# Kernel optimization log

Measured on AMD Instinct MI355X. Metric: run time of the kernel, lower is better.

Reference implementation:

```python
"""One inference step of a hybrid autoregressive decoder trunk (DEPTH layers) for two request groups sharing the same weights.

Per layer:
  h = adaLN(RMSNorm(x), c)
  P = h @ w_in  (single combined input projection; columns split into RWKV-7 columns, pooling columns, branch-gate columns)
  branch A: RWKV-7 time mixing (token shift, data-dependent decay, vector-valued delta-rule state update, per-head group norm, bonus, output gate)
  branch B: causal multi-scale pooling (windows 2/4/8/16 on four channel groups, cumulative-sum form, minus the token, per-group linear map, per-channel scale)
  merge: sigmoid(gate_A) * (A @ w_br_rwkv) + sigmoid(gate_B) * (B @ w_br_pool), then @ w_out; residual add with adaLN gate
  channel mixer: adaLN(RMSNorm(x)) -> squared-ReLU MLP (4*D_MODEL), residual add with adaLN gate
Final RMSNorm.

Inputs:
  x_prompt (BATCH, SEQ, D_MODEL), x_sample (DEC_BATCH, DEC_SEQ, D_MODEL)
  state_shift (DEPTH, DEC_BATCH, RWKV_COLS): last projected RWKV-7 row (token-shift buffer)
  state_pool  (DEPTH, DEC_BATCH, POOL_BUF, POOL_WIDTH): last 15 pooling-input rows
  state_wkv   (DEPTH, DEC_BATCH, N_HEADS, HEAD_SIZE, HEAD_SIZE): RWKV-7 matrix state [value, key]
  c_prompt (BATCH, D_MODEL), c_sample (DEC_BATCH, D_MODEL): conditioning vectors
  followed by the weights.
Output tuple:
  (y_prompt (BATCH, SEQ, D_MODEL), y_sample (DEC_BATCH, DEC_SEQ, D_MODEL),
   new_shift_prompt (DEPTH, BATCH, RWKV_COLS), new_pool_prompt (DEPTH, BATCH, POOL_BUF, POOL_WIDTH),
   new_wkv_prompt (DEPTH, BATCH, N_HEADS, HEAD_SIZE, HEAD_SIZE),
   new_shift_sample (DEPTH, DEC_BATCH, RWKV_COLS), new_pool_sample (DEPTH, DEC_BATCH, POOL_BUF, POOL_WIDTH),
   new_wkv_sample (DEPTH, DEC_BATCH, N_HEADS, HEAD_SIZE, HEAD_SIZE))
"""
import jax, jax.numpy as jnp
from jax import lax

D_MODEL = 1024
BATCH = 8
SEQ = 2048
DEPTH = 4
DEC_BATCH = 128
DEC_SEQ = 8
PAST_LEN = 16384

MIX_WIDTH = D_MODEL // 2
HEAD_SIZE = 64
N_HEADS = MIX_WIDTH // HEAD_SIZE
D_DECAY_LORA = 64
D_AAA_LORA = 64
D_MV_LORA = 32
D_GATE_LORA = 128
POOL_WIDTH = D_MODEL // 2
POOL_WINDOWS = (2, 4, 8, 16)
N_POOL_GROUPS = len(POOL_WINDOWS)
POOL_GROUP = POOL_WIDTH // N_POOL_GROUPS
POOL_BUF = max(POOL_WINDOWS) - 1
D_FF = 4 * D_MODEL
N_BRANCHES = 2
RWKV_COLS = 3 * MIX_WIDTH + D_DECAY_LORA + D_AAA_LORA + D_GATE_LORA
IN_COLS = RWKV_COLS + POOL_WIDTH + N_BRANCHES * D_MODEL
RWKV_SPLITS = (MIX_WIDTH, 2 * MIX_WIDTH, 3 * MIX_WIDTH,
               3 * MIX_WIDTH + D_DECAY_LORA, 3 * MIX_WIDTH + D_DECAY_LORA + D_AAA_LORA)
NORM_EPS = 1e-6
GN_EPS = 64e-5


V_NAMES = ("v0", "v1", "v2")


def rms_norm(x, g):
    xf = x.astype(jnp.float32)
    y = xf * lax.rsqrt(jnp.mean(xf * xf, axis=-1, keepdims=True) + NORM_EPS)
    return (y * g.astype(jnp.float32)).astype(x.dtype)


def ada_mod(c, w, b):
    m = jax.nn.silu(c) @ w + b
    shift, scale, gate = jnp.split(m, 3, axis=-1)
    return shift[:, None], scale[:, None], gate[:, None]


def wkv7_scan(state0, r, decay, k, v, kk, a):
    def step(S, inp):
        r_t, w_t, k_t, v_t, kk_t, a_t = inp
        sa = jnp.einsum("bhvk,bhk->bhv", S, -kk_t)
        S = (S * w_t[:, :, None, :]
             + sa[..., None] * (kk_t * a_t)[:, :, None, :]
             + v_t[..., None] * k_t[:, :, None, :])
        y = jnp.einsum("bhvk,bhk->bhv", S, r_t)
        return S, y
    xs = tuple(jnp.moveaxis(t, 1, 0) for t in (r, decay, k, v, kk, a))
    S, ys = lax.scan(step, state0, xs)
    return jnp.moveaxis(ys, 0, 1), S


def rwkv7_branch(pr, shift_prev, wkv_prev, v_first, lp):
    B, T, _ = pr.shape
    f32 = jnp.float32
    pr_prev = jnp.concatenate([shift_prev[:, None, :].astype(pr.dtype), pr[:, :-1]], axis=1)
    xl = pr + (pr_prev - pr) * lp["mu_shift"]
    r, k, v, xw, xa, xg = jnp.split(xl, RWKV_SPLITS, axis=-1)
    w_logit = (lp["w0"] + jnp.tanh(xw) @ lp["w2"]).astype(f32)
    decay = jnp.exp(-jnp.exp(-jax.nn.softplus(-w_logit) - 0.5))
    a = jax.nn.sigmoid(lp["a0"] + xa @ lp["a2"])
    g = jax.nn.sigmoid(xg) @ lp["g2"]
    if v_first is None:
        v_first = v
    else:
        v = v + (v_first - v) * jax.nn.sigmoid(lp["v0"] + (v @ lp["v1"]) @ lp["v2"])
    heads = lambda t: t.reshape(B, T, N_HEADS, HEAD_SIZE).astype(f32)
    kk = heads(k * lp["k_k"])
    kk = kk * lax.rsqrt(jnp.sum(kk * kk, axis=-1, keepdims=True) + 1e-12)
    k = k * (1 + (a - 1) * lp["k_a"])
    rh, kh, vh, ah = heads(r), heads(k), heads(v), heads(a)
    y, wkv_new = wkv7_scan(wkv_prev.astype(f32), rh, heads(decay), kh, vh, kk, ah)
    mean = jnp.mean(y, axis=-1, keepdims=True)
    var = jnp.mean(jnp.square(y - mean), axis=-1, keepdims=True)
    y = ((y - mean) * lax.rsqrt(var + GN_EPS)).reshape(B, T, MIX_WIDTH)
    y = y * lp["ln_w"].astype(f32) + lp["ln_b"].astype(f32)
    bonus = jnp.sum(rh * kh * lp["r_k"].astype(f32), axis=-1, keepdims=True) * vh
    y = (y + bonus.reshape(B, T, MIX_WIDTH)).astype(pr.dtype) * g
    return y, pr[:, -1], wkv_new, v_first


def pool_branch(pp, pool_prev, pos0, lp):
    B, T, _ = pp.shape
    buf = jnp.concatenate([pool_prev.astype(pp.dtype), pp], axis=1)
    cs = jnp.pad(jnp.cumsum(buf.astype(jnp.float32), axis=1), ((0, 0), (1, 0), (0, 0)))
    pos = pos0 + jnp.arange(T, dtype=jnp.int32)
    hi = cs[:, POOL_BUF + 1:]
    means = []
    for gi, win in enumerate(POOL_WINDOWS):
        ch = slice(gi * POOL_GROUP, (gi + 1) * POOL_GROUP)
        lo = cs[:, POOL_BUF + 1 - win: POOL_BUF + 1 - win + T, ch]
        cnt = jnp.minimum(pos + 1, win).astype(jnp.float32)[None, :, None]
        means.append((hi[..., ch] - lo) / cnt)
    pooled = jnp.concatenate(means, axis=-1).astype(pp.dtype) - pp
    z = jnp.einsum("btgc,gcd->btgd", pooled.reshape(B, T, N_POOL_GROUPS, POOL_GROUP), lp["pool_w"])
    return z.reshape(B, T, POOL_WIDTH) * lp["pool_scale"], buf[:, -POOL_BUF:]


def trunk(x, c, shift0, pool0, wkv0, pos0, W):
    shifts, pools, wkvs = [], [], []
    v_first = None
    for l in range(DEPTH):
        lp = {name: arr[l] for name, arr in W.items() if name not in V_NAMES}
        if l > 0:
            lp.update({name: W[name][l - 1] for name in V_NAMES})
        sh, sc, gt = ada_mod(c, lp["w_ada_mix"], lp["b_ada_mix"])
        h = rms_norm(x, lp["norm_mix"]) * (1 + sc) + sh
        P = h @ lp["w_in"]
        pr, pp, pg = jnp.split(P, [RWKV_COLS, RWKV_COLS + POOL_WIDTH], axis=-1)
        o_r, s_shift, s_wkv, v_first = rwkv7_branch(pr, shift0[l], wkv0[l], v_first, lp)
        o_p, s_pool = pool_branch(pp, pool0[l], pos0, lp)
        g_r, g_p = jnp.split(jax.nn.sigmoid(pg), 2, axis=-1)
        merged = g_r * (o_r @ lp["w_br_rwkv"]) + g_p * (o_p @ lp["w_br_pool"])
        x = x + gt * (merged @ lp["w_out"])
        sh, sc, gt = ada_mod(c, lp["w_ada_mlp"], lp["b_ada_mlp"])
        h = rms_norm(x, lp["norm_mlp"]) * (1 + sc) + sh
        x = x + gt * (jnp.square(jax.nn.relu(h @ lp["w_ff1"])) @ lp["w_ff2"])
        shifts.append(s_shift)
        pools.append(s_pool)
        wkvs.append(s_wkv)
    y = rms_norm(x, W["norm_final"])
    return y, jnp.stack(shifts), jnp.stack(pools), jnp.stack(wkvs)


def setup_inputs(seed: int = 0) -> dict:
    key = jax.random.key(seed)
    ks = iter(jax.random.split(key, 48))
    nrm = lambda shape, s: jax.random.normal(next(ks), shape, jnp.float32) * s
    uni = lambda shape, lo, hi: jax.random.uniform(next(ks), shape, jnp.float32, lo, hi)
    L, D, M = DEPTH, D_MODEL, MIX_WIDTH
    return {
        "x_prompt": nrm((BATCH, SEQ, D), 1.0),
        "x_sample": nrm((DEC_BATCH, DEC_SEQ, D), 1.0),
        "state_shift": nrm((L, DEC_BATCH, RWKV_COLS), 1.0),
        "state_pool": nrm((L, DEC_BATCH, POOL_BUF, POOL_WIDTH), 1.0),
        "state_wkv": nrm((L, DEC_BATCH, N_HEADS, HEAD_SIZE, HEAD_SIZE), 0.3),
        "c_prompt": nrm((BATCH, D), 1.0),
        "c_sample": nrm((DEC_BATCH, D), 1.0),
        "w_ada_mix": nrm((L, D, 3 * D), 0.5 * D ** -0.5),
        "b_ada_mix": nrm((L, 3 * D), 0.02),
        "norm_mix": 1.0 + nrm((L, D), 0.1),
        "w_in": nrm((L, D, IN_COLS), D ** -0.5),
        "mu_shift": uni((L, RWKV_COLS), 0.0, 1.0),
        "w0": uni((L, M), -6.0, 0.0),
        "w2": nrm((L, D_DECAY_LORA, M), 0.1),
        "a0": nrm((L, M), 0.1),
        "a2": nrm((L, D_AAA_LORA, M), D_AAA_LORA ** -0.5),
        "g2": nrm((L, D_GATE_LORA, M), D_GATE_LORA ** -0.5),
        "v0": nrm((L - 1, M), 0.1),
        "v1": nrm((L - 1, M, D_MV_LORA), M ** -0.5),
        "v2": nrm((L - 1, D_MV_LORA, M), D_MV_LORA ** -0.5),
        "k_k": 0.85 + nrm((L, M), 0.05),
        "k_a": 1.0 + nrm((L, M), 0.1),
        "r_k": nrm((L, N_HEADS, HEAD_SIZE), 0.1),
        "ln_w": 1.0 + nrm((L, M), 0.1),
        "ln_b": nrm((L, M), 0.01),
        "pool_w": nrm((L, N_POOL_GROUPS, POOL_GROUP, POOL_GROUP), POOL_GROUP ** -0.5),
        "pool_scale": 1.0 + nrm((L, POOL_WIDTH), 0.1),
        "w_br_rwkv": nrm((L, M, D), M ** -0.5),
        "w_br_pool": nrm((L, POOL_WIDTH, D), POOL_WIDTH ** -0.5),
        "w_out": nrm((L, D, D), D ** -0.5),
        "w_ada_mlp": nrm((L, D, 3 * D), 0.5 * D ** -0.5),
        "b_ada_mlp": nrm((L, 3 * D), 0.02),
        "norm_mlp": 1.0 + nrm((L, D), 0.1),
        "w_ff1": nrm((L, D, D_FF), D ** -0.5),
        "w_ff2": nrm((L, D_FF, D), D_FF ** -0.5),
        "norm_final": 1.0 + nrm((D,), 0.1),
    }


def reference(x_prompt, x_sample, state_shift, state_pool, state_wkv, c_prompt, c_sample,
              w_ada_mix, b_ada_mix, norm_mix, w_in, mu_shift, w0, w2, a0, a2, g2, v0, v1, v2,
              k_k, k_a, r_k, ln_w, ln_b, pool_w, pool_scale, w_br_rwkv, w_br_pool, w_out,
              w_ada_mlp, b_ada_mlp, norm_mlp, w_ff1, w_ff2, norm_final):
    W = {
        "w_ada_mix": w_ada_mix, "b_ada_mix": b_ada_mix, "norm_mix": norm_mix, "w_in": w_in,
        "mu_shift": mu_shift, "w0": w0, "w2": w2, "a0": a0, "a2": a2, "g2": g2,
        "v0": v0, "v1": v1, "v2": v2, "k_k": k_k, "k_a": k_a, "r_k": r_k,
        "ln_w": ln_w, "ln_b": ln_b, "pool_w": pool_w, "pool_scale": pool_scale,
        "w_br_rwkv": w_br_rwkv, "w_br_pool": w_br_pool, "w_out": w_out,
        "w_ada_mlp": w_ada_mlp, "b_ada_mlp": b_ada_mlp, "norm_mlp": norm_mlp,
        "w_ff1": w_ff1, "w_ff2": w_ff2, "norm_final": norm_final,
    }
    Bp = x_prompt.shape[0]
    shift0 = jnp.zeros((DEPTH, Bp, RWKV_COLS), x_prompt.dtype)
    pool0 = jnp.zeros((DEPTH, Bp, POOL_BUF, POOL_WIDTH), x_prompt.dtype)
    wkv0 = jnp.zeros((DEPTH, Bp, N_HEADS, HEAD_SIZE, HEAD_SIZE), jnp.float32)
    y_prompt, shift_p, pool_p, wkv_p = trunk(x_prompt, c_prompt, shift0, pool0, wkv0, 0, W)
    y_sample, shift_s, pool_s, wkv_s = trunk(x_sample, c_sample, state_shift, state_pool,
                                             state_wkv, PAST_LEN, W)
    return (y_prompt, y_sample, shift_p, pool_p, wkv_p, shift_s, pool_s, wkv_s)
```

## Files before the change

kernel.hip:

```cpp
#include <hip/hip_runtime.h>
#include <cstdio>
#include <cstdint>

#ifndef PROBE_DUP
#define PROBE_DUP -1
#endif
#define DUPN(k) ((args.dup == (k)) ? 2 : 1)
#ifndef MK_ONE_LAUNCH
#define MK_ONE_LAUNCH 1
#endif

#define GAS __attribute__((address_space(1)))
#define LAS __attribute__((address_space(3)))
typedef unsigned short bf16;
typedef unsigned v4u __attribute__((ext_vector_type(4)));
typedef unsigned v2u __attribute__((ext_vector_type(2)));
typedef float f32x4 __attribute__((ext_vector_type(4)));
typedef float f32x2 __attribute__((ext_vector_type(2)));
typedef short bf16x8 __attribute__((ext_vector_type(8)));

constexpr int D = 1024, DEPTH = 4, NSEQ_P = 8, T_P = 2048, NSEQ_S = 128, T_S = 8;
constexpr int MP = NSEQ_P * T_P, MS = NSEQ_S * T_S, M = MP + MS;
constexpr int NSEQ = NSEQ_P + NSEQ_S;
constexpr int MIX = 512, HS = 64, NH = 8, POOLW = 512, PGRP = 128, PBUF = 15, DFF = 4096;
constexpr int RWKV_COLS = 1792, IN_COLS = 4352;
constexpr int C_R = 0, C_K = 512, C_V = 1024, C_XW = 1536, C_XA = 1600, C_XG = 1664, C_PP = 1792, C_GR = 2304, C_GP = 3328;
constexpr int MODW = 8 * 3072;
constexpr int NWAVES = 8, NTHR = 512;

enum { I_XP = 0, I_XS, I_SSHIFT, I_SPOOL, I_SWKV, I_CP, I_CS, I_WADAMIX, I_BADAMIX, I_NORMMIX, I_WIN, I_MU, I_W0, I_W2, I_A0, I_A2, I_G2,
       I_V0, I_V1, I_V2, I_KK, I_KA, I_RK, I_LNW, I_LNB, I_POOLW, I_POOLS, I_WBRR, I_WBRP, I_WOUT, I_WADAMLP, I_BADAMLP, I_NORMMLP, I_WFF1, I_WFF2, I_NORMF, N_IN };
constexpr size_t O_Y = 0, O_SHP = (size_t)M * D, O_POP = O_SHP + 4 * 8 * 1792, O_WKP = O_POP + 4 * 8 * 15 * 512, O_SHS = O_WKP + 4 * 8 * 8 * 4096,
                 O_POS = O_SHS + 4 * 128 * 1792, O_WKS = O_POS + (size_t)4 * 128 * 15 * 512, O_END = O_WKS + (size_t)4 * 128 * 8 * 4096;

constexpr size_t MiB = 1u << 20;
constexpr size_t WS_CTL = 0, CTL_ZERO_BYTES = 1 * MiB;
constexpr size_t WS_MOD = 1 * MiB;
constexpr size_t WS_SC = 14 * MiB;
constexpr size_t WS_SH0 = 14 * MiB + 512 * 1024;
constexpr size_t WS_PH0 = 448 * MiB;
constexpr size_t WS_WIN = 16 * MiB;
constexpr size_t WS_WBR = 25 * MiB;
constexpr size_t WS_WOUT = 27 * MiB;
constexpr size_t WS_WFF1 = 29 * MiB;
constexpr size_t WS_WFF2 = 37 * MiB;
constexpr size_t WS_WSM = 45 * MiB;
constexpr size_t SM_LORA = 0, SM_POOL = 786432, SM_V12 = 1310720;
constexpr size_t WS_H = 48 * MiB;
constexpr size_t WS_P = 82 * MiB;
constexpr size_t WS_R = 227 * MiB, WS_K2 = 244 * MiB, WS_V = 261 * MiB, WS_KK = 278 * MiB, WS_B = 295 * MiB;
constexpr size_t WS_W = 312 * MiB;
constexpr size_t WS_ORP = 346 * MiB;
constexpr size_t WS_G = 380 * MiB;
constexpr size_t WS_VF = 397 * MiB;
constexpr size_t WS_Y = 414 * MiB;
constexpr size_t WS_POOLED = 414 * MiB, WS_XA = 431 * MiB;
constexpr size_t WS_END = 451 * MiB;

constexpr int CW_BAR = 4096;

constexpr int RING_BYTES = 131072, LDSCTL_OFF = RING_BYTES, MISC_OFF = LDSCTL_OFF + 320, LDS_BYTES = 147456;

typedef __bf16 bf16x2_t __attribute__((ext_vector_type(2)));
__device__ __forceinline__ unsigned cvt_pk_bf16(float lo, float hi) { f32x2 v = {lo, hi}; bf16x2_t b = __builtin_convertvector(v, bf16x2_t); return __builtin_bit_cast(unsigned, b); }
__device__ __forceinline__ float bf_lo(unsigned u) { return __builtin_bit_cast(float, u << 16); }
__device__ __forceinline__ float bf_hi(unsigned u) { return __builtin_bit_cast(float, u & 0xffff0000u); }
__device__ __forceinline__ float sigmoidf_(float x) { return 1.0f / (1.0f + __expf(-x)); }
__device__ __forceinline__ float tanhf_(float x) { return 1.0f - 2.0f / (1.0f + __expf(2.0f * x)); }
template <int CTRL> __device__ __forceinline__ float dpp_f(float x) { return __builtin_bit_cast(float, __builtin_amdgcn_update_dpp(0, __builtin_bit_cast(int, x), CTRL, 0xF, 0xF, true)); }
__device__ __forceinline__ float row16_sum(float x) { x += dpp_f<0xB1>(x); x += dpp_f<0x4E>(x); x += dpp_f<0x141>(x); x += dpp_f<0x140>(x); return x; }
__device__ __forceinline__ float row8_sum(float x) { x += dpp_f<0xB1>(x); x += dpp_f<0x4E>(x); x += dpp_f<0x141>(x); return x; }
__device__ __forceinline__ float wave_sum(float v) {
    v = row16_sum(v);
    const float a = __builtin_bit_cast(float, __builtin_amdgcn_readlane(__builtin_bit_cast(int, v), 0)), b = __builtin_bit_cast(float, __builtin_amdgcn_readlane(__builtin_bit_cast(int, v), 16)),
                c = __builtin_bit_cast(float, __builtin_amdgcn_readlane(__builtin_bit_cast(int, v), 32)), d = __builtin_bit_cast(float, __builtin_amdgcn_readlane(__builtin_bit_cast(int, v), 48));
    return (a + b) + (c + d);
}
__device__ __forceinline__ int lane_fresh() { int t; asm volatile("v_mbcnt_lo_u32_b32 %0, -1, 0\n\tv_mbcnt_hi_u32_b32 %0, -1, %0" : "=v"(t)); return t; }
__device__ __forceinline__ int launder_tid(int wave_u) { return wave_u * 64 + lane_fresh(); }
__device__ __forceinline__ int lane_id_() { return lane_fresh(); }
#define LDS_WAIT() asm volatile("s_waitcnt lgkmcnt(0)" ::: "memory")
#define VM_WAIT() asm volatile("s_waitcnt vmcnt(0)" ::: "memory")

namespace pg8 {
#define PG8_LAS __attribute__((address_space(3)))
typedef unsigned short bf16_t;
constexpr int BM = 256, BK = 64, HALF = 128, HTB = HALF * BK * 2, STAGE_BYTES = 8 * HTB, NXCD = 8, WGM = 8;

__host__ __device__ __forceinline__ int lds_byte(int r, int c) { const int st = (r >> 4) * 2 + (c >> 5), rr = r & 15, cc = c & 31, ob = rr * 64 + cc * 2; return st * 1024 + (ob ^ (((ob >> 9) & 1) << 5)); }
__host__ __device__ __forceinline__ void stage_rc(int b, int& R, int& C) { const int st = b / 1024, sb = b % 1024, swz = sb ^ (((sb >> 9) & 1) << 5); R = (st >> 1) * 16 + swz / 64; C = (st & 1) * 32 + (swz % 64) / 2; }
__host__ __device__ __forceinline__ int perm32(int rho) { const int n = rho >> 4, i = rho & 15; return 8 * (i >> 2) + 4 * n + (i & 3); }

struct Unit { int pm, pn; };
struct Gemm { const bf16_t* A; const bf16_t* Bt; int M, N, K; };

struct StaticOrder {
    int nM, nN, nwg, G, c;
    __host__ __device__ void init(int M_, int N_, int G_, int c_) { nM = M_ / BM; nN = N_ / BM; nwg = nM * nN; G = G_; c = c_; }
    __host__ __device__ bool next(int i, Unit& u) const {
        const long L = (long)i * G + c; if (L >= nwg) return false;
        int wgid = (int)L; { const int q = nwg / NXCD, r = nwg % NXCD, xcd = wgid % NXCD, off = wgid / NXCD; wgid = (xcd < r ? xcd * (q + 1) : r * (q + 1) + (xcd - r) * q) + off; }
        const int nig = WGM * nN, gid = wgid / nig, fm = gid * WGM, gsz = (nM - fm) < WGM ? (nM - fm) : WGM;
        u.pm = fm + ((wgid % nig) % gsz); u.pn = (wgid % nig) / gsz; return true;
    }
};

template <class Epi, class Sched, bool ALIGN_EPI = false, bool SP2 = false>
__device__ __forceinline__ void gemm_phase(PG8_LAS unsigned char* lds, const Gemm g, const Sched& S, const Epi& E, const int wave_u) {
    const int tid = launder_tid(wave_u), wid = __builtin_amdgcn_readfirstlane(tid >> 6), lane = tid & 63, wr = wid >> 2, wc = wid & 3, fr = lane & 15, fq = lane >> 4;
    const int K = g.K, nt = K / BK;
    unsigned voffA, voffB;
    { int R, C; stage_rc(tid * 16, R, C); const int Rb = (R & ~31) + perm32(R & 31); voffA = (unsigned)(R * K + C) * 2u; voffB = (unsigned)(Rb * K + C) * 2u; }
    const size_t r64step = (size_t)64 * K * 2;
    const size_t kstep = (size_t)(BK * 2);
    const size_t hstep = (size_t)HALF * K * 2;
    const size_t tstep = 2 * hstep;
    const unsigned ldsw = (unsigned)wid * 1024u;
    const int aoff = lds_byte(wr * 64 + fr, fq * 8), boff = lds_byte(wc * 32 + fr, fq * 8);
#define PG8_SA(b, h) (((b) * 2 + (h)) * HTB)
#define PG8_SB(b, h) ((4 + (b) * 2 + (h)) * HTB)
#define PG8_STAGE(bufoff, gbase, voff) do { _Pragma("unroll") for (int _i = 0; _i < 2; ++_i) \
        __builtin_amdgcn_global_load_lds((const unsigned*)((const char*)(gbase) + _i * r64step + (voff)), (PG8_LAS unsigned*)(lds + (bufoff) + ldsw + _i * 8192), 16, 0, 0); } while (0)
#define PG8_LDA(dst, b, h) do { _Pragma("unroll") for (int m = 0; m < 4; ++m) _Pragma("unroll") for (int k = 0; k < 2; ++k) dst[m][k] = *(const PG8_LAS bf16x8*)(lds + PG8_SA(b, h) + aoff + m * 2048 + k * 1024); } while (0)
#define PG8_LDB(dst, b, h) do { _Pragma("unroll") for (int n = 0; n < 2; ++n) _Pragma("unroll") for (int k = 0; k < 2; ++k) dst[n][k] = *(const PG8_LAS bf16x8*)(lds + PG8_SB(b, h) + boff + n * 2048 + k * 1024); } while (0)
#define PG8_MMA(ai, bj, At, Bt) do { __builtin_amdgcn_s_setprio(1); _Pragma("unroll") for (int m = 0; m < 4; ++m) _Pragma("unroll") for (int n = 0; n < 2; ++n) _Pragma("unroll") for (int k = 0; k < 2; ++k) \
        acc[ai][bj][m][n] = __builtin_amdgcn_mfma_f32_16x16x32_bf16(Bt[n][k], At[m][k], acc[ai][bj][m][n], 0, 0, 0); __builtin_amdgcn_s_setprio(0); } while (0)
#define PG8_WAIT_V(n) asm volatile("s_waitcnt vmcnt(" #n ")" ::: "memory")
#define PG8_WAIT_L(n) asm volatile("s_waitcnt lgkmcnt(" #n ")" ::: "memory")
#define PG8_BAR __builtin_amdgcn_s_barrier()
#define PG8_SCHED __builtin_amdgcn_sched_barrier(0)
    Unit cur, nxt; int ui = 0;
    if (!S.next(0, cur)) return;
    f32x4 acc[2][2][4][2];
#pragma unroll
    for (int a = 0; a < 2; ++a)
#pragma unroll
        for (int b = 0; b < 2; ++b)
#pragma unroll
            for (int m = 0; m < 4; ++m)
#pragma unroll
                for (int n = 0; n < 2; ++n) acc[a][b][m][n] = (f32x4){0.f, 0.f, 0.f, 0.f};
    bf16x8 At[4][2], B0[2][2], B1[2][2];
    const char* cA = (const char*)g.A + (size_t)cur.pm * tstep; const char* cB = (const char*)g.Bt + (size_t)cur.pn * tstep;
    if constexpr (SP2) {
        PG8_STAGE(PG8_SB(0, 0), cB, voffB); PG8_STAGE(PG8_SB(0, 1), cB + hstep, voffB); PG8_STAGE(PG8_SA(0, 0), cA, voffA); PG8_STAGE(PG8_SA(0, 1), cA + hstep, voffA);
        if (wr == 1) PG8_BAR;
        PG8_WAIT_V(2); PG8_BAR;
        PG8_STAGE(PG8_SB(1, 0), cB + kstep, voffB); PG8_STAGE(PG8_SA(1, 0), cA + kstep, voffA); PG8_STAGE(PG8_SB(1, 1), cB + hstep + kstep, voffB);
        PG8_WAIT_V(6); PG8_BAR;
    } else {
        PG8_STAGE(PG8_SB(0, 0), cB, voffB); PG8_STAGE(PG8_SA(0, 0), cA, voffA); PG8_STAGE(PG8_SB(0, 1), cB + hstep, voffB); PG8_STAGE(PG8_SA(0, 1), cA + hstep, voffA);
        if (wr == 1) PG8_BAR;
        PG8_WAIT_V(4); PG8_BAR;
        PG8_STAGE(PG8_SB(1, 0), cB + kstep, voffB); PG8_STAGE(PG8_SA(1, 0), cA + kstep, voffA); PG8_STAGE(PG8_SB(1, 1), cB + hstep + kstep, voffB);
        PG8_WAIT_V(6); PG8_BAR;
    }
    for (;;) {
        const bool has_next = S.next(ui + 1, nxt);
        const char* nA = has_next ? (const char*)g.A + (size_t)nxt.pm * tstep : cA; const char* nB = has_next ? (const char*)g.Bt + (size_t)nxt.pn * tstep : cB;
        for (int t = 0; t < nt; t += 2) {
            const bool last = (t == nt - 2);
            const char* a1 = cA + (size_t)(t + 1) * kstep;
            const char* a2 = last ? nA : cA + (size_t)(t + 2) * kstep; const char* b2 = last ? nB : cB + (size_t)(t + 2) * kstep;
            const char* a3 = a2 + kstep; const char* b3 = b2 + kstep;
            if constexpr (Epi::HOOK) { if (t == E.hook_t) E.hook(acc, cur, wr, wc, fr, fq); }
            if constexpr (SP2) {
            PG8_LDB(B0, 0, 0); PG8_LDB(B1, 0, 1); PG8_SCHED; PG8_LDA(At, 0, 0); PG8_STAGE(PG8_SA(1, 1), a1 + hstep, voffA);
            PG8_WAIT_V(8); PG8_WAIT_L(0); PG8_BAR; PG8_MMA(0, 0, At, B0); PG8_MMA(0, 1, At, B1); PG8_BAR; PG8_SCHED;
            PG8_LDA(At, 0, 1); PG8_STAGE(PG8_SB(0, 0), b2, voffB); PG8_STAGE(PG8_SB(0, 1), b2 + hstep, voffB); PG8_STAGE(PG8_SA(0, 0), a2, voffA);
            PG8_WAIT_V(8); PG8_WAIT_L(0); PG8_BAR; PG8_MMA(1, 0, At, B0); PG8_MMA(1, 1, At, B1); PG8_BAR; PG8_SCHED;
            PG8_LDB(B0, 1, 0); PG8_LDB(B1, 1, 1); PG8_SCHED; PG8_LDA(At, 1, 0); PG8_STAGE(PG8_SA(0, 1), a2 + hstep, voffA);
            PG8_WAIT_V(8); PG8_WAIT_L(0); PG8_BAR; PG8_MMA(0, 0, At, B0); PG8_MMA(0, 1, At, B1); PG8_BAR; PG8_SCHED;
            PG8_LDA(At, 1, 1); PG8_STAGE(PG8_SB(1, 0), b3, voffB); PG8_STAGE(PG8_SB(1, 1), b3 + hstep, voffB); PG8_STAGE(PG8_SA(1, 0), a3, voffA);
            PG8_WAIT_V(8); PG8_WAIT_L(0); PG8_BAR; PG8_MMA(1, 0, At, B0); PG8_MMA(1, 1, At, B1); PG8_BAR; PG8_SCHED;
            } else {
            PG8_LDB(B0, 0, 0); PG8_SCHED; PG8_LDA(At, 0, 0); PG8_STAGE(PG8_SA(1, 1), a1 + hstep, voffA);
            PG8_WAIT_L(8); PG8_BAR; PG8_WAIT_L(0); PG8_MMA(0, 0, At, B0); PG8_BAR; PG8_SCHED;
            PG8_LDB(B1, 0, 1); PG8_STAGE(PG8_SB(0, 0), b2, voffB);
            PG8_BAR; PG8_WAIT_L(0); PG8_MMA(0, 1, At, B1); PG8_BAR;
            PG8_LDA(At, 0, 1); PG8_STAGE(PG8_SA(0, 0), a2, voffA);
            PG8_BAR; PG8_WAIT_L(0); PG8_MMA(1, 0, At, B0); PG8_BAR; PG8_SCHED;
            PG8_STAGE(PG8_SB(0, 1), b2 + hstep, voffB);
            PG8_WAIT_V(6); PG8_BAR; PG8_MMA(1, 1, At, B1); PG8_BAR;
            PG8_LDB(B0, 1, 0); PG8_SCHED; PG8_LDA(At, 1, 0); PG8_STAGE(PG8_SA(0, 1), a2 + hstep, voffA);
            PG8_WAIT_L(8); PG8_BAR; PG8_WAIT_L(0); PG8_MMA(0, 0, At, B0); PG8_BAR; PG8_SCHED;
            PG8_LDB(B1, 1, 1); PG8_STAGE(PG8_SB(1, 0), b3, voffB);
            PG8_BAR; PG8_WAIT_L(0); PG8_MMA(0, 1, At, B1); PG8_BAR;
            PG8_LDA(At, 1, 1); PG8_STAGE(PG8_SA(1, 0), a3, voffA);
            PG8_BAR; PG8_WAIT_L(0); PG8_MMA(1, 0, At, B0); PG8_BAR; PG8_SCHED;
            PG8_STAGE(PG8_SB(1, 1), b3 + hstep, voffB);
            PG8_WAIT_V(6); PG8_BAR; PG8_MMA(1, 1, At, B1); PG8_BAR;
            }
        }
        if constexpr (ALIGN_EPI) { if (wr == 0) PG8_BAR; }
        E(acc, cur, wr, wc, fr, fq);
        if (!has_next) break;
#pragma unroll
        for (int a = 0; a < 2; ++a)
#pragma unroll
            for (int b = 0; b < 2; ++b)
#pragma unroll
                for (int m = 0; m < 4; ++m)
#pragma unroll
                    for (int n = 0; n < 2; ++n) acc[a][b][m][n] = (f32x4){0.f, 0.f, 0.f, 0.f};
        cur = nxt; cA = nA; cB = nB; ++ui;
        if constexpr (ALIGN_EPI) { if (wr == 1) PG8_BAR; }
    }
    PG8_WAIT_V(0);
    if constexpr (!ALIGN_EPI) { if (wr == 0) PG8_BAR; }
    PG8_BAR;
#undef PG8_SA
#undef PG8_SB
#undef PG8_STAGE
#undef PG8_LDA
#undef PG8_LDB
#undef PG8_MMA
#undef PG8_WAIT_V
#undef PG8_WAIT_L
#undef PG8_BAR
#undef PG8_SCHED
}
}

__device__ __forceinline__ int row_seq(int m) { return m < MP ? (m >> 11) : NSEQ_P + ((m - MP) >> 3); }
__device__ __forceinline__ int row_t(int m) { return m < MP ? (m & (T_P - 1)) : ((m - MP) & (T_S - 1)); }

struct EpiBase { static constexpr bool HOOK = false; int hook_t; };

struct EpiStoreBf16 {
    static constexpr bool HOOK = false; int hook_t;
    bf16* O; int ldc; int act;
    __device__ __forceinline__ void hook_apply(int, int, f32x4&, f32x4&) const {}
    __device__ __forceinline__ void apply(int row, int col, f32x4 v0, f32x4 v1) const {
        if (act == 1) {
#pragma unroll
            for (int j = 0; j < 4; ++j) { float a = fmaxf(v0[j], 0.f), b = fmaxf(v1[j], 0.f); v0[j] = a * a; v1[j] = b * b; } }
        v4u w; w.x = cvt_pk_bf16(v0[0], v0[1]); w.y = cvt_pk_bf16(v0[2], v0[3]); w.z = cvt_pk_bf16(v1[0], v1[1]); w.w = cvt_pk_bf16(v1[2], v1[3]);
        *(v4u*)(O + (size_t)row * ldc + col) = w;
    }
    __device__ __forceinline__ void hook(f32x4 (&)[2][2][4][2], const pg8::Unit&, int, int, int, int) const {}
    __device__ __forceinline__ void operator()(const f32x4 (&acc)[2][2][4][2], const pg8::Unit& u, int wr, int wc, int fr, int fq) const {
        { const int ln__ = lane_fresh(); fr = ln__ & 15; fq = ln__ >> 4; }
        const int row0 = u.pm * 256 + wr * 64 + fr, col0 = u.pn * 256 + wc * 32 + 8 * fq;
#pragma unroll
        for (int ai = 0; ai < 2; ++ai)
#pragma unroll
            for (int m = 0; m < 4; ++m) { bf16* rowp = O + (size_t)(row0 + ai * 128 + m * 16) * ldc + col0;
#pragma unroll
                for (int bj = 0; bj < 2; ++bj) { f32x4 v0 = acc[ai][bj][m][0], v1 = acc[ai][bj][m][1];
                    if (act == 1) {
#pragma unroll
                        for (int j = 0; j < 4; ++j) { float a = fmaxf(v0[j], 0.f), b = fmaxf(v1[j], 0.f); v0[j] = a * a; v1[j] = b * b; } }
                    v4u w; w.x = cvt_pk_bf16(v0[0], v0[1]); w.y = cvt_pk_bf16(v0[2], v0[3]); w.z = cvt_pk_bf16(v1[0], v1[1]); w.w = cvt_pk_bf16(v1[2], v1[3]);
                    *(v4u*)(rowp + bj * 128) = w; } }
    }
};

struct EpiMod {
    static constexpr bool HOOK = false; int hook_t;
    float* O; const float* bmix; const float* bmlp;
    __device__ __forceinline__ void hook(f32x4 (&)[2][2][4][2], const pg8::Unit&, int, int, int, int) const {}
    __device__ __forceinline__ void operator()(const f32x4 (&acc)[2][2][4][2], const pg8::Unit& u, int wr, int wc, int fr, int fq) const {
        { const int ln__ = lane_fresh(); fr = ln__ & 15; fq = ln__ >> 4; }
        const int row0 = u.pm * 256 + wr * 64 + fr, col0 = u.pn * 256 + wc * 32 + 8 * fq;
        const int mat = (u.pn * 256) / 3072, l = mat >> 1, which = mat & 1;
        const float* bias = (which ? bmlp : bmix) + l * 3072 - mat * 3072;
#pragma unroll
        for (int ai = 0; ai < 2; ++ai)
#pragma unroll
            for (int m = 0; m < 4; ++m) { const int row = row0 + ai * 128 + m * 16; if (row >= NSEQ) continue;
#pragma unroll
                for (int bj = 0; bj < 2; ++bj) { const int col = col0 + bj * 128;
                    const f32x4 b0 = *(const f32x4*)(bias + col), b1 = *(const f32x4*)(bias + col + 4);
                    *(f32x4*)(O + (size_t)row * MODW + col) = acc[ai][bj][m][0] + b0; *(f32x4*)(O + (size_t)row * MODW + col + 4) = acc[ai][bj][m][1] + b1; } }
    }
};

struct EpiRes {
    static constexpr bool HOOK = false; int hook_t;
    float* X; const float* gate;
    __device__ __forceinline__ void hook_apply(int, int, f32x4&, f32x4&) const {}
    __device__ __forceinline__ void apply(int row, int col, f32x4 v0, f32x4 v1) const {
        const float* gr = gate + (size_t)row_seq(row) * MODW + col; float* xr = X + (size_t)row * D + col;
        const f32x4 g0 = *(const f32x4*)gr, g1 = *(const f32x4*)(gr + 4);
        f32x4 x0 = *(const f32x4*)xr, x1 = *(const f32x4*)(xr + 4);
        x0 += g0 * v0; x1 += g1 * v1;
        *(f32x4*)xr = x0; *(f32x4*)(xr + 4) = x1;
    }
    __device__ __forceinline__ void hook(f32x4 (&)[2][2][4][2], const pg8::Unit&, int, int, int, int) const {}
    __device__ __forceinline__ void operator()(const f32x4 (&acc)[2][2][4][2], const pg8::Unit& u, int wr, int wc, int fr, int fq) const {
        { const int ln__ = lane_fresh(); fr = ln__ & 15; fq = ln__ >> 4; }
        const int row0 = u.pm * 256 + wr * 64 + fr, col0 = u.pn * 256 + wc * 32 + 8 * fq;
#pragma unroll
        for (int ai = 0; ai < 2; ++ai)
#pragma unroll
            for (int m = 0; m < 4; ++m) { const int row = row0 + ai * 128 + m * 16; const float* gr = gate + (size_t)row_seq(row) * MODW; float* xr = X + (size_t)row * D;
#pragma unroll
                for (int bj = 0; bj < 2; ++bj) { const int col = col0 + bj * 128;
                    const f32x4 g0 = *(const f32x4*)(gr + col), g1 = *(const f32x4*)(gr + col + 4);
                    f32x4 x0 = *(const f32x4*)(xr + col), x1 = *(const f32x4*)(xr + col + 4);
                    x0 += g0 * acc[ai][bj][m][0]; x1 += g1 * acc[ai][bj][m][1];
                    *(f32x4*)(xr + col) = x0; *(f32x4*)(xr + col + 4) = x1; } }
    }
};

struct EpiMerge {
    static constexpr bool HOOK = true; int hook_t;
    const bf16* P; bf16* O;
    __device__ __forceinline__ void hook_apply(int row, int col, f32x4& v0, f32x4& v1) const {
        const bf16* pr = P + (size_t)row * IN_COLS + col; const v4u a = *(const v4u*)(pr + C_GR), b = *(const v4u*)(pr + C_GP);
        const float ga[8] = {bf_lo(a.x), bf_hi(a.x), bf_lo(a.y), bf_hi(a.y), bf_lo(a.z), bf_hi(a.z), bf_lo(a.w), bf_hi(a.w)};
        const float gb[8] = {bf_lo(b.x), bf_hi(b.x), bf_lo(b.y), bf_hi(b.y), bf_lo(b.z), bf_hi(b.z), bf_lo(b.w), bf_hi(b.w)};
#pragma unroll
        for (int j = 0; j < 4; ++j) { v0[j] *= (1.0f + __expf(-gb[j])) / (1.0f + __expf(-ga[j])); v1[j] *= (1.0f + __expf(-gb[4 + j])) / (1.0f + __expf(-ga[4 + j])); }
    }
    __device__ __forceinline__ void apply(int row, int col, f32x4 v0, f32x4 v1) const {
        const v4u b = *(const v4u*)(P + (size_t)row * IN_COLS + C_GP + col);
        const float gb[8] = {bf_lo(b.x), bf_hi(b.x), bf_lo(b.y), bf_hi(b.y), bf_lo(b.z), bf_hi(b.z), bf_lo(b.w), bf_hi(b.w)};
#pragma unroll
        for (int j = 0; j < 4; ++j) { v0[j] *= sigmoidf_(gb[j]); v1[j] *= sigmoidf_(gb[4 + j]); }
        v4u w; w.x = cvt_pk_bf16(v0[0], v0[1]); w.y = cvt_pk_bf16(v0[2], v0[3]); w.z = cvt_pk_bf16(v1[0], v1[1]); w.w = cvt_pk_bf16(v1[2], v1[3]);
        *(v4u*)(O + (size_t)row * D + col) = w;
    }
    __device__ __forceinline__ void hook(f32x4 (&acc)[2][2][4][2], const pg8::Unit& u, int wr, int wc, int fr, int fq) const {
        { const int ln__ = lane_fresh(); fr = ln__ & 15; fq = ln__ >> 4; }
        const int row0 = u.pm * 256 + wr * 64 + fr, col0 = u.pn * 256 + wc * 32 + 8 * fq;
#pragma unroll
        for (int ai = 0; ai < 2; ++ai)
#pragma unroll
            for (int m = 0; m < 4; ++m) { const bf16* pr = P + (size_t)(row0 + ai * 128 + m * 16) * IN_COLS + col0;
#pragma unroll
                for (int bj = 0; bj < 2; ++bj) { const v4u a = *(const v4u*)(pr + C_GR + bj * 128), b = *(const v4u*)(pr + C_GP + bj * 128);
                    float ga[8] = {bf_lo(a.x), bf_hi(a.x), bf_lo(a.y), bf_hi(a.y), bf_lo(a.z), bf_hi(a.z), bf_lo(a.w), bf_hi(a.w)};
                    float gb[8] = {bf_lo(b.x), bf_hi(b.x), bf_lo(b.y), bf_hi(b.y), bf_lo(b.z), bf_hi(b.z), bf_lo(b.w), bf_hi(b.w)};
#pragma unroll
                    for (int j = 0; j < 4; ++j) { acc[ai][bj][m][0][j] *= (1.0f + __expf(-gb[j])) / (1.0f + __expf(-ga[j]));
                                                  acc[ai][bj][m][1][j] *= (1.0f + __expf(-gb[4 + j])) / (1.0f + __expf(-ga[4 + j])); } } }
    }
    __device__ __forceinline__ void operator()(const f32x4 (&acc)[2][2][4][2], const pg8::Unit& u, int wr, int wc, int fr, int fq) const {
        { const int ln__ = lane_fresh(); fr = ln__ & 15; fq = ln__ >> 4; }
        const int row0 = u.pm * 256 + wr * 64 + fr, col0 = u.pn * 256 + wc * 32 + 8 * fq;
#pragma unroll
        for (int ai = 0; ai < 2; ++ai)
#pragma unroll
            for (int m = 0; m < 4; ++m) { const size_t row = (size_t)(row0 + ai * 128 + m * 16); const bf16* pr = P + row * IN_COLS + col0;
#pragma unroll
                for (int bj = 0; bj < 2; ++bj) { const v4u b = *(const v4u*)(pr + C_GP + bj * 128);
                    float gb[8] = {bf_lo(b.x), bf_hi(b.x), bf_lo(b.y), bf_hi(b.y), bf_lo(b.z), bf_hi(b.z), bf_lo(b.w), bf_hi(b.w)};
                    f32x4 v0 = acc[ai][bj][m][0], v1 = acc[ai][bj][m][1];
#pragma unroll
                    for (int j = 0; j < 4; ++j) { v0[j] *= sigmoidf_(gb[j]); v1[j] *= sigmoidf_(gb[4 + j]); }
                    v4u w; w.x = cvt_pk_bf16(v0[0], v0[1]); w.y = cvt_pk_bf16(v0[2], v0[3]); w.z = cvt_pk_bf16(v1[0], v1[1]); w.w = cvt_pk_bf16(v1[2], v1[3]);
                    *(v4u*)(O + row * D + col0 + bj * 128) = w; } }
    }
};

#define EPI_BIG_OPERATOR() \
    __device__ __forceinline__ void hook(f32x4 (&)[2][2][4][2], const pg8::Unit&, int, int, int, int) const {} \
    __device__ __forceinline__ void operator()(const f32x4 (&acc)[2][2][4][2], const pg8::Unit& u, int wr, int wc, int fr, int fq) const { \
        { const int ln__ = lane_fresh(); fr = ln__ & 15; fq = ln__ >> 4; } \
        const int row0 = u.pm * 256 + wr * 64 + fr, col0 = u.pn * 256 + wc * 32 + 8 * fq; \
        _Pragma("unroll") for (int ai = 0; ai < 2; ++ai) _Pragma("unroll") for (int m = 0; m < 4; ++m) _Pragma("unroll") for (int bj = 0; bj < 2; ++bj) \
            apply(row0 + ai * 128 + m * 16, col0 + bj * 128, acc[ai][bj][m][0], acc[ai][bj][m][1]); }

__device__ __forceinline__ void unpack8(const v4u u, float (&f)[8]) { f[0] = bf_lo(u.x); f[1] = bf_hi(u.x); f[2] = bf_lo(u.y); f[3] = bf_hi(u.y); f[4] = bf_lo(u.z); f[5] = bf_hi(u.z); f[6] = bf_lo(u.w); f[7] = bf_hi(u.w); }
__device__ __forceinline__ v4u pack8u(const float (&f)[8]) { v4u u; u.x = cvt_pk_bf16(f[0], f[1]); u.y = cvt_pk_bf16(f[2], f[3]); u.z = cvt_pk_bf16(f[4], f[5]); u.w = cvt_pk_bf16(f[6], f[7]); return u; }

struct EpiLora {
    static constexpr bool HOOK = false; int hook_t;
    float* Wd; const bf16* KX; bf16* K2; const bf16* KK; bf16* Bb; bf16* Gb; const float* w0; const float* a0; const float* ka;
    __device__ __forceinline__ void apply(int row, int col, f32x4 v0, f32x4 v1) const {
        const int ty = col >> 9, c = col & 511; const size_t o = (size_t)row * MIX + c;
        const float acc[8] = {v0[0], v0[1], v0[2], v0[3], v1[0], v1[1], v1[2], v1[3]};
        if (ty == 0) { const f32x4 b0 = *(const f32x4*)(w0 + c), b1 = *(const f32x4*)(w0 + c + 4); f32x4 o0, o1;
#pragma unroll
            for (int j = 0; j < 4; ++j) { o0[j] = __expf(-0.6065306597126334f * sigmoidf_(b0[j] + acc[j])); o1[j] = __expf(-0.6065306597126334f * sigmoidf_(b1[j] + acc[4 + j])); }
            *(f32x4*)(Wd + o) = o0; *(f32x4*)(Wd + o + 4) = o1;
        } else if (ty == 1) { const f32x4 b0 = *(const f32x4*)(a0 + c), b1 = *(const f32x4*)(a0 + c + 4), k0 = *(const f32x4*)(ka + c), k1 = *(const f32x4*)(ka + c + 4);
            float k[8], kk[8], k2[8], bb[8]; unpack8(*(const v4u*)(KX + o), k); unpack8(*(const v4u*)(KK + o), kk);
#pragma unroll
            for (int j = 0; j < 8; ++j) { const float a = sigmoidf_((j < 4 ? b0[j & 3] : b1[j & 3]) + acc[j]); k2[j] = k[j] * (1.0f + (a - 1.0f) * (j < 4 ? k0[j & 3] : k1[j & 3])); bb[j] = kk[j] * a; }
            *(v4u*)(K2 + o) = pack8u(k2); *(v4u*)(Bb + o) = pack8u(bb);
        } else { *(v4u*)(Gb + o) = pack8u(acc); }
    }
    EPI_BIG_OPERATOR()
};
struct EpiPool {
    static constexpr bool HOOK = false; int hook_t;
    bf16* ORP; const float* scale;
    __device__ __forceinline__ void apply(int row, int col, f32x4 v0, f32x4 v1) const {
        const f32x4 s0 = *(const f32x4*)(scale + col), s1 = *(const f32x4*)(scale + col + 4); v0 *= s0; v1 *= s1;
        v4u w; w.x = cvt_pk_bf16(v0[0], v0[1]); w.y = cvt_pk_bf16(v0[2], v0[3]); w.z = cvt_pk_bf16(v1[0], v1[1]); w.w = cvt_pk_bf16(v1[2], v1[3]);
        *(v4u*)(ORP + (size_t)row * D + MIX + col) = w;
    }
    EPI_BIG_OPERATOR()
};
struct EpiVmix {
    static constexpr bool HOOK = false; int hook_t;
    const bf16* VX; bf16* V; const bf16* VF; const float* v0p;
    __device__ __forceinline__ void apply(int row, int col, f32x4 a0_, f32x4 a1_) const {
        const size_t o = (size_t)row * MIX + col; const f32x4 b0 = *(const f32x4*)(v0p + col), b1 = *(const f32x4*)(v0p + col + 4);
        const float acc[8] = {a0_[0], a0_[1], a0_[2], a0_[3], a1_[0], a1_[1], a1_[2], a1_[3]};
        float v[8], vf[8], r[8]; unpack8(*(const v4u*)(VX + o), v); unpack8(*(const v4u*)(VF + o), vf);
#pragma unroll
        for (int j = 0; j < 8; ++j) r[j] = v[j] + (vf[j] - v[j]) * sigmoidf_((j < 4 ? b0[j & 3] : b1[j & 3]) + acc[j]);
        *(v4u*)(V + o) = pack8u(r);
    }
    EPI_BIG_OPERATOR()
};

#define MFMA16(a, b, c) __builtin_amdgcn_mfma_f32_16x16x32_bf16((a), (b), (c), 0, 0, 0)
template <class Epi>
__device__ __forceinline__ void sgemm_tiles(LAS unsigned char* lds, const bf16* A, const bf16* Bt, int N, int K, const Epi& E, int t0, int tstep, int tend, const int wave_u) {
    const int tid = launder_tid(wave_u), wid = __builtin_amdgcn_readfirstlane(tid >> 6), lane = tid & 63, fr = lane & 15, fq = lane >> 4, wm = wid & 3, wn = wid >> 2;
    int R, C; pg8::stage_rc(tid * 16, R, C);
    const int Rb = (R & ~31) + pg8::perm32(R & 31);
    const unsigned ldsw = (unsigned)wid * 1024u;
    const int aoff = pg8::lds_byte(wm * 16 + fr, fq * 8), boff = 8192 + pg8::lds_byte(wn * 32 + fr, fq * 8);
    const int nk = K / 64;
#define SG_STAGE(slot, kt) do { __builtin_amdgcn_global_load_lds((const unsigned*)(ag + (size_t)(kt) * 64), (LAS unsigned*)(lds + (slot) * 16384 + ldsw), 16, 0, 0); \
                                __builtin_amdgcn_global_load_lds((const unsigned*)(bg + (size_t)(kt) * 64), (LAS unsigned*)(lds + (slot) * 16384 + 8192 + ldsw), 16, 0, 0); } while (0)
    for (int t = t0; t < tend; t += tstep) {
        const int rt = t & 15, ct = t >> 4, r0 = MP + 64 * rt, c0 = 64 * ct;
        const bf16* ag = A + (size_t)(r0 + R) * K + C; const bf16* bg = Bt + (size_t)(c0 + Rb) * K + C;
        f32x4 acc0 = (f32x4){0.f, 0.f, 0.f, 0.f}, acc1 = acc0;
        SG_STAGE(0, 0); SG_STAGE(1, 1); SG_STAGE(2, 2);
        for (int kt = 0; kt < nk; ++kt) {
            if (kt + 2 < nk) asm volatile("s_waitcnt vmcnt(4)" ::: "memory"); else if (kt + 1 < nk) asm volatile("s_waitcnt vmcnt(2)" ::: "memory"); else asm volatile("s_waitcnt vmcnt(0)" ::: "memory");
            __builtin_amdgcn_s_barrier();
            if (kt + 3 < nk) SG_STAGE((kt + 3) & 3, kt + 3);
            if constexpr (Epi::HOOK) { if (kt == E.hook_t) E.hook_apply(r0 + wm * 16 + fr, c0 + wn * 32 + 8 * fq, acc0, acc1); }
            const LAS unsigned char* sl = lds + (kt & 3) * 16384;
            const bf16x8 a0 = *(const LAS bf16x8*)(sl + aoff), a1 = *(const LAS bf16x8*)(sl + aoff + 1024);
            const bf16x8 b00 = *(const LAS bf16x8*)(sl + boff), b01 = *(const LAS bf16x8*)(sl + boff + 1024), b10 = *(const LAS bf16x8*)(sl + boff + 2048), b11 = *(const LAS bf16x8*)(sl + boff + 3072);
            acc0 = MFMA16(b00, a0, acc0); acc1 = MFMA16(b10, a0, acc1);
            acc0 = MFMA16(b01, a1, acc0); acc1 = MFMA16(b11, a1, acc1);
        }
        E.apply(r0 + wm * 16 + fr, c0 + wn * 32 + 8 * fq, acc0, acc1);
        __builtin_amdgcn_s_barrier();
    }
#undef SG_STAGE
}

#define XB_TMO      128
#define XB_XCNT(j)  (256  + 64 * (j))
#define XB_XSUB(j)  (1280 + 64 * (j))
#define XB_XGEN(j)  (2304 + 64 * (j))
#define XB_TOP      3328
#define XB_TOPGEN   3392
#define XCD_BAR_WORDS 3456
#define XB_SPIN_CAP (1u << 22)

__device__ __forceinline__ unsigned xb_ld(unsigned* p)              { return __hip_atomic_load(p, __ATOMIC_RELAXED, __HIP_MEMORY_SCOPE_AGENT); }
__device__ __forceinline__ unsigned xb_add(unsigned* p, unsigned v) { return __hip_atomic_fetch_add(p, v, __ATOMIC_RELAXED, __HIP_MEMORY_SCOPE_AGENT); }
__device__ __forceinline__ unsigned xb_xcc_id() { return (unsigned)__builtin_amdgcn_s_getreg((3 << 11) | 20) & 0xFu; }
#define XB_SPIN(cond, bar) do { unsigned _sp = 0; while (cond) { __builtin_amdgcn_s_sleep(1); \
    if ((++_sp & 255u) == 0u) { if (xb_ld(&(bar)[XB_TMO])) break; if (_sp > XB_SPIN_CAP) { atomicAdd(&(bar)[XB_TMO], 1u); break; } } } } while (0)

struct XcdBarrier { unsigned* bar; unsigned x; volatile LAS unsigned* st; };

__device__ __forceinline__ XcdBarrier xcd_barrier_post(unsigned* bar, volatile LAS unsigned* st, const int wave_u) {
    XcdBarrier b; b.bar = bar; b.x = xb_xcc_id(); b.st = st;
    if (wave_u == 0 && lane_id_() == 0) (void)xb_add(&bar[XB_XCNT(b.x)], 1u);
    return b;
}
__device__ __forceinline__ void xcd_barrier_complete(unsigned* bar, unsigned x, unsigned& nloc, unsigned& nx) {
    const unsigned G = gridDim.x * gridDim.y * gridDim.z;
    unsigned sum, cnt, mine, sp = 0u;
    for (;;) {
        sum = 0u; cnt = 0u; mine = 0u;
#pragma unroll
        for (unsigned j = 0; j < 16; ++j) { const unsigned c = xb_ld(&bar[XB_XCNT(j)]); sum += c; cnt += (c > 0u) ? 1u : 0u; mine = (j == x) ? c : mine; }
        if (sum == G) break;
        __builtin_amdgcn_s_sleep(1);
        if ((++sp & 255u) == 0u) { if (xb_ld(&bar[XB_TMO])) break; if (sp > XB_SPIN_CAP) { atomicAdd(&bar[XB_TMO], 1u); break; } }
    }
    nloc = mine > 0u ? mine : 1u; nx = cnt > 0u ? cnt : 1u;
}
__device__ __forceinline__ void xcd_barrier(const XcdBarrier& b, const int wave_u) {
    asm volatile("s_waitcnt vmcnt(0)" ::: "memory");
    __syncthreads();
    if (wave_u == 0 && lane_id_() == 0) {
        unsigned* bar = b.bar;
        __builtin_amdgcn_s_waitcnt(0);
        unsigned nloc = b.st[0], nx = b.st[1];
        if (nloc == 0u) { xcd_barrier_complete(bar, b.x, nloc, nx); b.st[0] = nloc; b.st[1] = nx; }
        const unsigned old = xb_add(&bar[XB_XSUB(b.x)], 1u);
        const unsigned gen = old / nloc;
        if (old + 1u == (gen + 1u) * nloc) {
            __builtin_amdgcn_fence(__ATOMIC_RELEASE, "agent");
            asm volatile("s_waitcnt vmcnt(0)" ::: "memory");
            const unsigned og = xb_add(&bar[XB_TOP], 1u);
            const unsigned tg = og / nx;
            if (og + 1u == (tg + 1u) * nx) xb_add(&bar[XB_TOPGEN], 1u);
            else XB_SPIN(xb_ld(&bar[XB_TOPGEN]) == tg, bar);
            __builtin_amdgcn_fence(__ATOMIC_ACQUIRE, "agent");
            xb_add(&bar[XB_XGEN(b.x)], 1u);
            asm volatile("s_waitcnt vmcnt(0)" ::: "memory");
        } else {
            XB_SPIN(xb_ld(&bar[XB_XGEN(b.x)]) == gen, bar);
            __builtin_amdgcn_fence(__ATOMIC_ACQUIRE, "agent");
            asm volatile("s_waitcnt vmcnt(0)" ::: "memory");
        }
    }
    __syncthreads();
}

struct Args { const float* in[N_IN]; float* out; unsigned char* ws; int ph_lo, ph_hi, dup, pad; };

__device__ __forceinline__ void transpose_item(const float* W, int N, bf16* WT, int ldt, int item, LAS float* scr, int lane) {
    const int nblk = N / 32, kb = item / nblk, nb = item % nblk, k0 = 64 * kb, n0 = 32 * nb;
#pragma unroll 8
    for (int i = 0; i < 32; ++i) { const int kk = 2 * i + (lane >> 5); scr[kk * 33 + (lane & 31)] = W[(size_t)(k0 + kk) * N + n0 + (lane & 31)]; }
    LDS_WAIT(); asm volatile("" ::: "memory");
    const int c = lane & 7;
#pragma unroll
    for (int j = 0; j < 4; ++j) { const int n = (lane >> 3) + 8 * j; const LAS float* s = scr + (8 * c) * 33 + n;
        v4u o; o.x = cvt_pk_bf16(s[0 * 33], s[1 * 33]); o.y = cvt_pk_bf16(s[2 * 33], s[3 * 33]); o.z = cvt_pk_bf16(s[4 * 33], s[5 * 33]); o.w = cvt_pk_bf16(s[6 * 33], s[7 * 33]);
        *(v4u*)(WT + (size_t)(n0 + n) * ldt + k0 + 8 * c) = o; }
    LDS_WAIT(); asm volatile("" ::: "memory");
}

__device__ __forceinline__ void load_xl8(const bf16* prow, const bf16* pprev, const float* mu, float (&o)[8]) {
    const v4u cu = *(const v4u*)prow, pu = *(const v4u*)pprev;
    const f32x4 m0 = *(const f32x4*)mu, m1 = *(const f32x4*)(mu + 4);
    const float cur[8] = {bf_lo(cu.x), bf_hi(cu.x), bf_lo(cu.y), bf_hi(cu.y), bf_lo(cu.z), bf_hi(cu.z), bf_lo(cu.w), bf_hi(cu.w)};
    const float pv[8] = {bf_lo(pu.x), bf_hi(pu.x), bf_lo(pu.y), bf_hi(pu.y), bf_lo(pu.z), bf_hi(pu.z), bf_lo(pu.w), bf_hi(pu.w)};
#pragma unroll
    for (int i = 0; i < 4; ++i) { o[i] = cur[i] + (pv[i] - cur[i]) * m0[i]; o[4 + i] = cur[4 + i] + (pv[4 + i] - cur[4 + i]) * m1[i]; }
}
__device__ __forceinline__ void load_xl4(const bf16* prow, const bf16* pprev, const float* mu, float (&o)[4]) {
    const v2u cu = *(const v2u*)prow, pu = *(const v2u*)pprev; const f32x4 m0 = *(const f32x4*)mu;
    const float cur[4] = {bf_lo(cu.x), bf_hi(cu.x), bf_lo(cu.y), bf_hi(cu.y)}, pv[4] = {bf_lo(pu.x), bf_hi(pu.x), bf_lo(pu.y), bf_hi(pu.y)};
#pragma unroll
    for (int i = 0; i < 4; ++i) o[i] = cur[i] + (pv[i] - cur[i]) * m0[i];
}
__device__ __forceinline__ bf16x8 pack8(const float (&f)[8]) {
    v4u u; u.x = cvt_pk_bf16(f[0], f[1]); u.y = cvt_pk_bf16(f[2], f[3]); u.z = cvt_pk_bf16(f[4], f[5]); u.w = cvt_pk_bf16(f[6], f[7]);
    return __builtin_bit_cast(bf16x8, u);
}
__device__ __forceinline__ v2u pack4(float a, float b, float c, float d) { v2u u; u.x = cvt_pk_bf16(a, b); u.y = cvt_pk_bf16(c, d); return u; }

__device__ __forceinline__ const float* arg_in(const Args& a, int i) { asm volatile("" : "+s"(i)); return a.in[i]; }
__global__ void __launch_bounds__(NTHR, 2) mk_fwd(Args args) {
    extern __shared__ __attribute__((aligned(16))) unsigned char lds_raw[];
    LAS unsigned char* lds = (LAS unsigned char*)lds_raw;
    const int G = gridDim.x, NGW = G * NWAVES;
#define PH_IDS() const int tid = launder_tid(wave_u), lane = tid & 63, wave = __builtin_amdgcn_readfirstlane(tid >> 6), gw = blockIdx.x * NWAVES + wave; LAS float* scr = (LAS float*)(lds + wave * 16384); (void)lane; (void)gw; (void)scr
    unsigned* ctl = (unsigned*)(args.ws + WS_CTL);
    volatile LAS unsigned* MISC = (volatile LAS unsigned*)(lds + MISC_OFF);
    const int wave_u = __builtin_amdgcn_readfirstlane((int)threadIdx.x >> 6);
    for (int u = wave_u * 64 + lane_id_(); u < (LDS_BYTES - LDSCTL_OFF) / 4; u += NTHR) ((LAS unsigned*)(lds + LDSCTL_OFF))[u] = 0u;
    __syncthreads();
    const int lo = args.ph_lo, hi = args.ph_hi;
    XcdBarrier bar; bar.bar = ctl + CW_BAR; bar.x = 0; bar.st = nullptr;
    if (hi - lo > 1) bar = xcd_barrier_post(ctl + CW_BAR, MISC + 8, wave_u);
#define IN(k) (lo <= (k) && (k) < hi)
#define SEAM(k) do { if (IN(k) && IN((k) + 1)) xcd_barrier(bar, wave_u); } while (0)
#define SAMPLE_TILES(Abuf, Btp, N_, K_, E_, nbig) do { const int nt_ = 16 * ((N_) / 64), rem_ = (nbig) % G; int first_ = 0, cnt_ = G; if (rem_ > 0 && rem_ <= G / 2) { first_ = rem_; cnt_ = G - rem_; } \
        if ((int)blockIdx.x >= first_) sgemm_tiles(lds, Abuf, Btp, N_, K_, E_, (int)blockIdx.x - first_, cnt_, nt_, wave_u); } while (0)

#define PH_PTRS() unsigned char* ws = args.ws; float* out = args.out; int l = L_; asm volatile("" : "+s"(ws), "+s"(out), "+s"(l)); (void)l; \
    float* X = out + O_Y; \
    float* MOD = (float*)(ws + WS_MOD); \
    bf16* SC = (bf16*)(ws + WS_SC); \
    bf16* H = (bf16*)(ws + WS_H); \
    bf16* P = (bf16*)(ws + WS_P); \
    bf16* Rb = (bf16*)(ws + WS_R); bf16* K2b = (bf16*)(ws + WS_K2); bf16* Vb = (bf16*)(ws + WS_V); bf16* KKb = (bf16*)(ws + WS_KK); bf16* Bb = (bf16*)(ws + WS_B); \
    float* Wd = (float*)(ws + WS_W); \
    bf16* ORP = (bf16*)(ws + WS_ORP); bf16* Gb = (bf16*)(ws + WS_G); bf16* VF = (bf16*)(ws + WS_VF); \
    float* Y = (float*)(ws + WS_Y); \
    bf16* WIN_T = (bf16*)(ws + WS_WIN); bf16* WBR_T = (bf16*)(ws + WS_WBR); bf16* WOUT_T = (bf16*)(ws + WS_WOUT); bf16* WFF1_T = (bf16*)(ws + WS_WFF1); bf16* WFF2_T = (bf16*)(ws + WS_WFF2); \
    bf16* WLORA_T = (bf16*)(ws + WS_WSM + SM_LORA); bf16* WPOOL_T = (bf16*)(ws + WS_WSM + SM_POOL); bf16* V12_T = (bf16*)(ws + WS_WSM + SM_V12); \
    bf16* POOLED = (bf16*)(ws + WS_POOLED); bf16* XA = (bf16*)(ws + WS_XA); \
    bf16* ADA_T = P; \
    (void)X; (void)MOD; (void)SC; (void)H; (void)P; (void)Rb; (void)K2b; (void)Vb; (void)KKb; (void)Bb; (void)Wd; (void)ORP; (void)Gb; (void)VF; (void)Y; (void)WIN_T; (void)WBR_T; (void)WOUT_T; (void)WFF1_T; (void)WFF2_T; (void)WLORA_T; (void)WPOOL_T; (void)V12_T; (void)POOLED; (void)XA; (void)ADA_T
#define ARG(i) arg_in(args, (i))
    int ph = 0, L_ = 0;
    if (IN(ph)) for (int rep_ = 0; rep_ < DUPN(10); ++rep_) { PH_PTRS(); PH_IDS();
        constexpr int I_ADA = (D / 64) * (3072 / 32);
        for (int it = gw; it < 8 * I_ADA; it += NGW) { const int mat = it / I_ADA, r = it % I_ADA, l = mat >> 1, which = mat & 1;
            const float* W = (which ? ARG(I_WADAMLP) : ARG(I_WADAMIX)) + (size_t)l * D * 3072;
            transpose_item(W, 3072, ADA_T + (size_t)mat * 3072 * D, D, r, scr, lane); }
        for (int r = gw; r < 256; r += NGW) {
            const float* c = r < NSEQ_P ? ARG(I_CP) + (size_t)r * D : ARG(I_CS) + (size_t)(r - NSEQ_P) * D;
#pragma unroll
            for (int j = 0; j < 4; ++j) { f32x4 v = (f32x4){0.f, 0.f, 0.f, 0.f}; if (r < NSEQ) v = *(const f32x4*)(c + 4 * lane + 256 * j);
#pragma unroll
                for (int i = 0; i < 4; ++i) v[i] = v[i] * sigmoidf_(v[i]);
                *(v2u*)(SC + (size_t)r * D + 4 * lane + 256 * j) = pack4(v[0], v[1], v[2], v[3]); } }
        for (int m = gw; m < M; m += NGW) {
            const float* src = m < MP ? ARG(I_XP) + (size_t)m * D : ARG(I_XS) + (size_t)(m - MP) * D;
#pragma unroll
            for (int j = 0; j < 4; ++j) *(f32x4*)(X + (size_t)m * D + 4 * lane + 256 * j) = *(const f32x4*)(src + 4 * lane + 256 * j); }
    }
    SEAM(ph); ++ph;
    if (IN(ph)) for (int rep_ = 0; rep_ < DUPN(11); ++rep_) { PH_PTRS();
        pg8::Gemm g{SC, ADA_T, 256, MODW, D}; pg8::StaticOrder S; S.init(256, MODW, G, (int)blockIdx.x);
        EpiMod E{0, MOD, ARG(I_BADAMIX), ARG(I_BADAMLP)};
        pg8::gemm_phase<EpiMod, pg8::StaticOrder, true, true>(lds, g, S, E, wave_u);
    }
    SEAM(ph); ++ph;

    for (L_ = 0; L_ < DEPTH; ++L_) {
#define modmix (MOD + (size_t)(2 * l) * 3072)
#define modmlp (MOD + (size_t)(2 * l + 1) * 3072)
        if (IN(ph)) for (int rep_ = 0; rep_ < DUPN(0); ++rep_) { PH_PTRS(); PH_IDS();
            constexpr int N_IN_ = (D / 64) * (IN_COLS / 32), N_BR = (MIX / 64) * (D / 32), N_OUT = (D / 64) * (D / 32), N_F1 = (D / 64) * (DFF / 32), N_F2 = (DFF / 64) * (D / 32);
            constexpr int TOT = N_IN_ + 2 * N_BR + N_OUT + N_F1 + N_F2;
            for (int it = gw; it < TOT; it += NGW) { int r = it;
                if (r < N_IN_) { transpose_item(ARG(I_WIN) + (size_t)l * D * IN_COLS, IN_COLS, WIN_T, D, r, scr, lane); continue; } r -= N_IN_;
                if (r < N_BR) { transpose_item(ARG(I_WBRR) + (size_t)l * MIX * D, D, WBR_T, D, r, scr, lane); continue; } r -= N_BR;
                if (r < N_BR) { transpose_item(ARG(I_WBRP) + (size_t)l * POOLW * D, D, WBR_T + MIX, D, r, scr, lane); continue; } r -= N_BR;
                if (r < N_OUT) { transpose_item(ARG(I_WOUT) + (size_t)l * D * D, D, WOUT_T, D, r, scr, lane); continue; } r -= N_OUT;
                if (r < N_F1) { transpose_item(ARG(I_WFF1) + (size_t)l * D * DFF, DFF, WFF1_T, D, r, scr, lane); continue; } r -= N_F1;
                transpose_item(ARG(I_WFF2) + (size_t)l * DFF * D, D, WFF2_T, DFF, r, scr, lane);
            }
            {
                const float* w2 = ARG(I_W2) + (size_t)l * 64 * MIX; const float* a2 = ARG(I_A2) + (size_t)l * 64 * MIX; const float* g2 = ARG(I_G2) + (size_t)l * 128 * MIX;
                const float* pw = ARG(I_POOLW) + (size_t)l * 4 * PGRP * PGRP;
                const int gt = blockIdx.x * NTHR + tid, GT = G * NTHR;
                for (int e = gt; e < 1536 * 256; e += GT) { const int n = e >> 8, k = e & 255, ty = n >> 9, nn = n & 511; float v = 0.f;
                    if (ty == 0) { if (k < 64) v = w2[(size_t)k * MIX + nn]; } else if (ty == 1) { if (k >= 64 && k < 128) v = a2[(size_t)(k - 64) * MIX + nn]; } else { if (k >= 128) v = g2[(size_t)(k - 128) * MIX + nn]; }
                    WLORA_T[e] = (bf16)(cvt_pk_bf16(v, 0.f) & 0xffffu); }
                for (int e = gt; e < 512 * 512; e += GT) { const int d = e >> 9, k = e & 511, g = d >> 7; float v = 0.f;
                    if ((k >> 7) == g) v = pw[((size_t)g * PGRP + (k & 127)) * PGRP + (d & 127)];
                    WPOOL_T[e] = (bf16)(cvt_pk_bf16(v, 0.f) & 0xffffu); }
                if (l > 0) { const float* v1 = ARG(I_V1) + (size_t)(l - 1) * MIX * 32; const float* v2 = ARG(I_V2) + (size_t)(l - 1) * 32 * MIX;
                    for (int e = gt; e < 512 * 512; e += GT) { const int n = e >> 9, k = e & 511; float acc = 0.f;
#pragma unroll 8
                        for (int j = 0; j < 32; ++j) acc += v1[(size_t)k * 32 + j] * v2[(size_t)j * MIX + n];
                        V12_T[e] = (bf16)(cvt_pk_bf16(acc, 0.f) & 0xffffu); } }
            }
            {
                bf16* SH0 = (bf16*)(ws + WS_SH0); bf16* PH0 = (bf16*)(ws + WS_PH0);
                const float* ss = ARG(I_SSHIFT) + (size_t)l * NSEQ_S * RWKV_COLS; const float* sp = ARG(I_SPOOL) + (size_t)l * NSEQ_S * PBUF * POOLW;
                for (int e = blockIdx.x * NTHR + tid; e < NSEQ * RWKV_COLS / 2; e += G * NTHR) { const int e2 = 2 * e - NSEQ_P * RWKV_COLS;
                    *(unsigned*)(SH0 + 2 * e) = e2 >= 0 ? cvt_pk_bf16(ss[e2], ss[e2 + 1]) : 0u; }
                for (int e = blockIdx.x * NTHR + tid; e < NSEQ * PBUF * POOLW / 2; e += G * NTHR) { const int e2 = 2 * e - NSEQ_P * PBUF * POOLW;
                    *(unsigned*)(PH0 + 2 * e) = e2 >= 0 ? cvt_pk_bf16(sp[e2], sp[e2 + 1]) : 0u; }
            }
            const float* nw = ARG(I_NORMMIX) + (size_t)l * D;
            for (int m = gw; m < M; m += NGW) {
                const float* xr = X + (size_t)m * D; const float* mo = modmix + (size_t)row_seq(m) * MODW;
                f32x4 v[4]; float s = 0.f;
#pragma unroll
                for (int j = 0; j < 4; ++j) { v[j] = *(const f32x4*)(xr + 4 * lane + 256 * j); s += (v[j][0] * v[j][0] + v[j][1] * v[j][1]) + (v[j][2] * v[j][2] + v[j][3] * v[j][3]); }
                const float rstd = 1.0f / sqrtf(wave_sum(s) * (1.0f / D) + 1e-6f);
#pragma unroll
                for (int j = 0; j < 4; ++j) { const int c = 4 * lane + 256 * j; const f32x4 g = *(const f32x4*)(nw + c), sh = *(const f32x4*)(mo + c), sc = *(const f32x4*)(mo + 1024 + c);
                    f32x4 o;
#pragma unroll
                    for (int i = 0; i < 4; ++i) o[i] = v[j][i] * rstd * g[i] * (1.0f + sc[i]) + sh[i];
                    *(v2u*)(H + (size_t)m * D + c) = pack4(o[0], o[1], o[2], o[3]); }
            }
        }
        SEAM(ph); ++ph;
        if (IN(ph)) for (int rep_ = 0; rep_ < DUPN(1); ++rep_) { PH_PTRS();
            pg8::Gemm g{H, WIN_T, MP, IN_COLS, D}; pg8::StaticOrder S; S.init(MP, IN_COLS, G, (int)blockIdx.x);
            EpiStoreBf16 E{0, P, IN_COLS, 0};
            pg8::gemm_phase<EpiStoreBf16, pg8::StaticOrder, true, true>(lds, g, S, E, wave_u);
            SAMPLE_TILES(H, WIN_T, IN_COLS, D, E, (MP / 256) * (IN_COLS / 256));
        }
        SEAM(ph); ++ph;
        if (IN(ph)) for (int rep_ = 0; rep_ < DUPN(2); ++rep_) { PH_PTRS(); PH_IDS();
            const float* spool = ARG(I_SPOOL) + (size_t)l * NSEQ_S * PBUF * POOLW; const float* mu = ARG(I_MU) + (size_t)l * RWKV_COLS; const float* kkw = ARG(I_KK) + (size_t)l * MIX;
            const bf16* SH0 = (const bf16*)(ws + WS_SH0); const bf16* PH0 = (const bf16*)(ws + WS_PH0);
            for (int idx = blockIdx.x * NTHR + tid; idx < NSEQ * (RWKV_COLS / 4 + PBUF * POOLW / 4); idx += G * NTHR) {
                if (idx < NSEQ * (RWKV_COLS / 4)) {
                    const int seq = idx / (RWKV_COLS / 4), c = 4 * (idx % (RWKV_COLS / 4));
                    const int mlast = seq < NSEQ_P ? seq * T_P + T_P - 1 : MP + (seq - NSEQ_P) * T_S + T_S - 1;
                    const v2u u = *(const v2u*)(P + (size_t)mlast * IN_COLS + c);
                    float* so = seq < NSEQ_P ? out + O_SHP + ((size_t)l * NSEQ_P + seq) * RWKV_COLS + c : out + O_SHS + ((size_t)l * NSEQ_S + (seq - NSEQ_P)) * RWKV_COLS + c;
                    *(f32x4*)so = (f32x4){bf_lo(u.x), bf_hi(u.x), bf_lo(u.y), bf_hi(u.y)};
                } else {
                    const int r = idx - NSEQ * (RWKV_COLS / 4), seq = r / (PBUF * POOLW / 4), rem = r % (PBUF * POOLW / 4), i = rem / (POOLW / 4), c = 4 * (rem % (POOLW / 4));
                    f32x4 v;
                    if (seq >= NSEQ_P && i < 7) v = *(const f32x4*)(spool + ((size_t)(seq - NSEQ_P) * PBUF + 8 + i) * POOLW + c);
                    else { const int row = seq < NSEQ_P ? seq * T_P + T_P - 15 + i : MP + (seq - NSEQ_P) * T_S + i - 7;
                        const v2u u = *(const v2u*)(P + (size_t)row * IN_COLS + C_PP + c); v = (f32x4){bf_lo(u.x), bf_hi(u.x), bf_lo(u.y), bf_hi(u.y)}; }
                    float* po = seq < NSEQ_P ? out + O_POP + (((size_t)l * NSEQ_P + seq) * PBUF + i) * POOLW + c : out + O_POS + (((size_t)l * NSEQ_S + (seq - NSEQ_P)) * PBUF + i) * POOLW + c;
                    *(f32x4*)po = v;
                }
            }
            for (int m = gw; m < M; m += NGW) {
                const int seq = row_seq(m), t = row_t(m);
                const bf16* prow = P + (size_t)m * IN_COLS; const bf16* pprev = t > 0 ? prow - IN_COLS : SH0 + (size_t)seq * RWKV_COLS;
                const int c8 = 8 * lane; const size_t o = (size_t)m * MIX + c8;
                float xr[8], xk[8], xv[8];
                load_xl8(prow + C_R + c8, pprev + C_R + c8, mu + C_R + c8, xr);
                load_xl8(prow + C_K + c8, pprev + C_K + c8, mu + C_K + c8, xk);
                load_xl8(prow + C_V + c8, pprev + C_V + c8, mu + C_V + c8, xv);
                *(v4u*)(Rb + o) = pack8u(xr); *(v4u*)(H + (size_t)M * MIX + o) = pack8u(xk);
                { const v4u pv = pack8u(xv); if (l == 0) { *(v4u*)(Vb + o) = pv; *(v4u*)(VF + o) = pv; } else *(v4u*)(H + o) = pv; }
                { const f32x4 w0_ = *(const f32x4*)(kkw + c8), w1_ = *(const f32x4*)(kkw + c8 + 4); float kk[8]; float ss = 0.f;
#pragma unroll
                  for (int j = 0; j < 8; ++j) { kk[j] = xk[j] * (j < 4 ? w0_[j & 3] : w1_[j & 3]); ss += kk[j] * kk[j]; }
                  ss = row8_sum(ss);
                  const float rn = 1.0f / sqrtf(ss + 1e-12f);
#pragma unroll
                  for (int j = 0; j < 8; ++j) kk[j] *= rn;
                  *(v4u*)(KKb + o) = pack8u(kk); }
                if (lane < 32) { float xx[8]; load_xl8(prow + C_XW + c8, pprev + C_XW + c8, mu + C_XW + c8, xx);
#pragma unroll
                    for (int j = 0; j < 8; ++j) xx[j] = lane < 8 ? tanhf_(xx[j]) : (lane < 16 ? xx[j] : sigmoidf_(xx[j]));
                    *(v4u*)(XA + (size_t)m * 256 + c8) = pack8u(xx); }
                { const int win = 2 << (lane >> 4); float sum[8], cur[8];
                  unpack8(*(const v4u*)(prow + C_PP + c8), cur);
#pragma unroll
                  for (int j = 0; j < 8; ++j) sum[j] = cur[j];
#pragma unroll 5
                  for (int i = 1; i < 16; ++i) { if (i < win) { const int tt = t - i;
                      const bf16* src = tt >= 0 ? prow - (size_t)i * IN_COLS + C_PP + c8 : PH0 + ((size_t)seq * PBUF + (PBUF + tt)) * POOLW + c8;
                      float x[8]; unpack8(*(const v4u*)src, x);
#pragma unroll
                      for (int j = 0; j < 8; ++j) sum[j] += x[j]; } }
                  const float inv = 1.0f / (float)((seq < NSEQ_P && t + 1 < win) ? t + 1 : win);
#pragma unroll
                  for (int j = 0; j < 8; ++j) sum[j] = sum[j] * inv - cur[j];
                  *(v4u*)(POOLED + o) = pack8u(sum); }
            }
        }
        SEAM(ph); ++ph;
        if (IN(ph)) for (int rep_ = 0; rep_ < DUPN(13); ++rep_) { PH_PTRS();
            { pg8::Gemm g{XA, WLORA_T, M, 1536, 256}; pg8::StaticOrder S; S.init(M, 1536, G, (int)blockIdx.x);
              EpiLora E{0, Wd, H + (size_t)M * MIX, K2b, KKb, Bb, Gb, ARG(I_W0) + (size_t)l * MIX, ARG(I_A0) + (size_t)l * MIX, ARG(I_KA) + (size_t)l * MIX};
              pg8::gemm_phase<EpiLora, pg8::StaticOrder, true, true>(lds, g, S, E, wave_u); }
            { pg8::Gemm g{POOLED, WPOOL_T, M, 512, 512}; pg8::StaticOrder S; S.init(M, 512, G, (int)((blockIdx.x + 104) % G));
              EpiPool E{0, ORP, ARG(I_POOLS) + (size_t)l * POOLW};
              pg8::gemm_phase<EpiPool, pg8::StaticOrder, true, true>(lds, g, S, E, wave_u); }
            if (l > 0) { pg8::Gemm g{H, V12_T, M, 512, 512}; pg8::StaticOrder S; S.init(M, 512, G, (int)((blockIdx.x + 224) % G));
              EpiVmix E{0, H, Vb, VF, ARG(I_V0) + (size_t)(l - 1) * MIX};
              pg8::gemm_phase<EpiVmix, pg8::StaticOrder, true, true>(lds, g, S, E, wave_u); }
        }
        SEAM(ph); ++ph;
        if (IN(ph)) for (int rep_ = 0; rep_ < DUPN(3); ++rep_) { PH_PTRS(); PH_IDS();
            constexpr int SB_F = 5 * 1024 + 256 + 4096;
            LAS float* lbase = (LAS float*)lds;
            constexpr int NITEM = NSEQ * NH * 4;
            const bool is_ld = wave >= 4;
            const int rl = lane >> 4, kq = lane & 15, lrow = (wave & 3) * 4 + rl;
            const int j = tid - 256, js = j >> 4, jk = (j & 15) * 4, jr = j & 15;
            for (int item = blockIdx.x; item < NITEM; item += G) {
                const int seq = item >> 5, hh = (item >> 2) & 7, qtr = item & 3;
                const int T = seq < NSEQ_P ? T_P : T_S, mbase = seq < NSEQ_P ? seq * T_P : MP + (seq - NSEQ_P) * T_S;
                const int CH = T < 16 ? T : 16, nch = T / CH;
                const int vg = 16 * qtr + lrow;
                f32x4 S = (f32x4){0.f, 0.f, 0.f, 0.f};
                if (!is_ld && seq >= NSEQ_P) S = *(const f32x4*)(ARG(I_SWKV) + ((((size_t)l * NSEQ_S + (seq - NSEQ_P)) * NH + hh) * HS + vg) * HS + 4 * kq);
                f32x4 pw = (f32x4){0.f, 0.f, 0.f, 0.f}; v2u pkk = (v2u){0u, 0u}, pb = pkk, pk = pkk, pr = pkk; unsigned short pv = 0;
                const bool sact = is_ld && js < CH;
#define SCAN_LOAD(c0) do { if (sact) { const size_t mm = (size_t)(mbase + (c0) + js) * MIX + 64 * hh; pw = *(const f32x4*)(Wd + mm + jk); pkk = *(const v2u*)(KKb + mm + jk); pb = *(const v2u*)(Bb + mm + jk); \
                    pk = *(const v2u*)(K2b + mm + jk); pr = *(const v2u*)(Rb + mm + jk); pv = Vb[mm + 16 * qtr + jr]; } } while (0)
#define SCAN_STORE(bf) do { if (sact) { LAS float* b_ = lbase + (bf) * SB_F; *(LAS f32x4*)(b_ + js * 64 + jk) = pw; *(LAS f32x4*)(b_ + 1024 + js * 64 + jk) = (f32x4){bf_lo(pkk.x), bf_hi(pkk.x), bf_lo(pkk.y), bf_hi(pkk.y)}; \
                    *(LAS f32x4*)(b_ + 2048 + js * 64 + jk) = (f32x4){-bf_lo(pb.x), -bf_hi(pb.x), -bf_lo(pb.y), -bf_hi(pb.y)}; *(LAS f32x4*)(b_ + 3072 + js * 64 + jk) = (f32x4){bf_lo(pk.x), bf_hi(pk.x), bf_lo(pk.y), bf_hi(pk.y)}; \
                    *(LAS f32x4*)(b_ + 4096 + js * 64 + jk) = (f32x4){bf_lo(pr.x), bf_hi(pr.x), bf_lo(pr.y), bf_hi(pr.y)}; b_[5120 + js * 16 + jr] = bf_lo((unsigned)pv); } } while (0)
#define SCAN_YOUT(bf, c0) do { if (sact) { const LAS float* y_ = lbase + (bf) * SB_F + 5376 + js * 256 + jr * 16; const f32x4 a_ = *(const LAS f32x4*)y_, b2_ = *(const LAS f32x4*)(y_ + 4), c_ = *(const LAS f32x4*)(y_ + 8), d_ = *(const LAS f32x4*)(y_ + 12); \
                    const f32x4 t_ = (a_ + b2_) + (c_ + d_); Y[(size_t)(mbase + (c0) + js) * MIX + 64 * hh + 16 * qtr + jr] = (t_[0] + t_[1]) + (t_[2] + t_[3]); } } while (0)
                SCAN_LOAD(0);
                SCAN_STORE(0);
                if (nch > 1) SCAN_LOAD(CH);
                __syncthreads();
                for (int ch = 0; ch < nch; ++ch) {
                    const int bf = ch & 1;
                    if (is_ld) {
                        if (ch + 1 < nch) SCAN_STORE(bf ^ 1);
                        if (ch + 2 < nch) SCAN_LOAD((ch + 2) * CH);
                        if (ch > 0) SCAN_YOUT(bf ^ 1, (ch - 1) * CH);
                    } else {
                        const LAS float* b_ = lbase + bf * SB_F;
                        LAS float* yp_ = lbase + bf * SB_F + 5376 + lrow * 16 + kq;
                        f32x2 Slo = __builtin_shufflevector(S, S, 0, 1), Shi = __builtin_shufflevector(S, S, 2, 3);
#define SCAN_CP(X, s2) { const f32x2 vv2 = (f32x2){vv##X, vv##X}; \
                                f32x2 dp = Slo * __builtin_shufflevector(kk4##X, kk4##X, 0, 1); dp = Shi * __builtin_shufflevector(kk4##X, kk4##X, 2, 3) + dp; \
                                const float sa = row16_sum(dp[0] + dp[1]); \
                                const f32x2 sa2 = (f32x2){sa, sa}; \
                                f32x2 tlo = Slo * __builtin_shufflevector(w4##X, w4##X, 0, 1), thi = Shi * __builtin_shufflevector(w4##X, w4##X, 2, 3); \
                                tlo = vv2 * __builtin_shufflevector(k4##X, k4##X, 0, 1) + tlo; thi = vv2 * __builtin_shufflevector(k4##X, k4##X, 2, 3) + thi; \
                                Slo = sa2 * __builtin_shufflevector(nb4##X, nb4##X, 0, 1) + tlo; Shi = sa2 * __builtin_shufflevector(nb4##X, nb4##X, 2, 3) + thi; \
                                f32x2 yp = Slo * __builtin_shufflevector(r4##X, r4##X, 0, 1); yp = Shi * __builtin_shufflevector(r4##X, r4##X, 2, 3) + yp; \
                                yv[s2] = yp[0] + yp[1]; }
#define SCAN_ALD(X, s) asm volatile("ds_read_b128 %0, %6 offset:%8\n\tds_read_b128 %1, %6 offset:%9\n\tds_read_b128 %2, %6 offset:%10\n\tds_read_b128 %3, %6 offset:%11\n\tds_read_b128 %4, %6 offset:%12\n\tds_read_b32 %5, %7 offset:%13" \
                                : "=&v"(w4##X), "=&v"(kk4##X), "=&v"(nb4##X), "=&v"(k4##X), "=&v"(r4##X), "=&v"(vv##X) : "v"(a4_), "v"(av_), "n"((s) * 256), "n"(4096 + (s) * 256), "n"(8192 + (s) * 256), "n"(12288 + (s) * 256), "n"(16384 + (s) * 256), "n"(20480 + (s) * 64)); \
                                __builtin_amdgcn_sched_barrier(0);
#define SCAN_AW(X) __builtin_amdgcn_sched_barrier(0); asm volatile("s_waitcnt lgkmcnt(0)" : "+v"(w4##X), "+v"(kk4##X), "+v"(nb4##X), "+v"(k4##X), "+v"(r4##X), "+v"(vv##X)); __builtin_amdgcn_sched_barrier(0);
#define SCAN_PAIR(s) SCAN_ALD(B, (s) + 1) SCAN_CP(A, s) SCAN_AW(B) SCAN_ALD(A, (s) + 2) SCAN_CP(B, (s) + 1) SCAN_AW(A)
                        float yv[16];
                        if (CH == 16) {
                            const unsigned a4_ = (unsigned)(unsigned long long)(b_ + 4 * kq), av_ = (unsigned)(unsigned long long)(b_ + lrow);
                            f32x4 w4A, kk4A, nb4A, k4A, r4A, w4B, kk4B, nb4B, k4B, r4B; float vvA, vvB;
                            SCAN_ALD(A, 0) SCAN_AW(A)
                            SCAN_PAIR(0) SCAN_PAIR(2) SCAN_PAIR(4) SCAN_PAIR(6) SCAN_PAIR(8) SCAN_PAIR(10) SCAN_PAIR(12)
                            SCAN_ALD(B, 15) SCAN_CP(A, 14) SCAN_AW(B) SCAN_CP(B, 15)
#pragma unroll
                            for (int s2 = 0; s2 < 16; ++s2) yp_[s2 * 256] = yv[s2];
                        } else {
#pragma unroll
                            for (int s2 = 0; s2 < 8; ++s2) {
                                const f32x4 w4Z = *(const LAS f32x4*)(b_ + s2 * 64 + 4 * kq), kk4Z = *(const LAS f32x4*)(b_ + 1024 + s2 * 64 + 4 * kq), nb4Z = *(const LAS f32x4*)(b_ + 2048 + s2 * 64 + 4 * kq),
                                            k4Z = *(const LAS f32x4*)(b_ + 3072 + s2 * 64 + 4 * kq), r4Z = *(const LAS f32x4*)(b_ + 4096 + s2 * 64 + 4 * kq); const float vvZ = b_[5120 + s2 * 16 + lrow];
                                SCAN_CP(Z, s2) }
#pragma unroll
                            for (int s2 = 0; s2 < 8; ++s2) yp_[s2 * 256] = yv[s2];
                        }
#undef SCAN_ALD
#undef SCAN_AW
#undef SCAN_CP
#undef SCAN_PAIR
                        S = (f32x4){Slo[0], Slo[1], Shi[0], Shi[1]};
                    }
                    __syncthreads();
                }
                if (is_ld) SCAN_YOUT((nch - 1) & 1, (nch - 1) * CH);
                else { float* so = seq < NSEQ_P ? out + O_WKP + ((((size_t)l * NSEQ_P + seq) * NH + hh) * HS + vg) * HS + 4 * kq
                                                : out + O_WKS + ((((size_t)l * NSEQ_S + (seq - NSEQ_P)) * NH + hh) * HS + vg) * HS + 4 * kq;
                    *(f32x4*)so = S; }
                __syncthreads();
            }
#undef SCAN_LOAD
#undef SCAN_STORE
#undef SCAN_YOUT
        }
        SEAM(ph); ++ph;
        if (IN(ph)) for (int rep_ = 0; rep_ < DUPN(4); ++rep_) { PH_PTRS(); PH_IDS();
            const float* lnw = ARG(I_LNW) + (size_t)l * MIX; const float* lnb = ARG(I_LNB) + (size_t)l * MIX; const float* rk = ARG(I_RK) + (size_t)l * MIX;
            const int c = 8 * lane;
            for (int m = gw; m < M; m += NGW) {
                const f32x4 y0 = *(const f32x4*)(Y + (size_t)m * MIX + c), y1 = *(const f32x4*)(Y + (size_t)m * MIX + c + 4);
                float y[8] = {y0[0], y0[1], y0[2], y0[3], y1[0], y1[1], y1[2], y1[3]};
                float s = 0.f;
#pragma unroll
                for (int i = 0; i < 8; ++i) s += y[i];
                s = row8_sum(s);
                const float mean = s * (1.0f / 64.0f); float q2 = 0.f;
#pragma unroll
                for (int i = 0; i < 8; ++i) { y[i] -= mean; q2 += y[i] * y[i]; }
                q2 = row8_sum(q2);
                const float rstd = 1.0f / sqrtf(q2 * (1.0f / 64.0f) + 64e-5f);
                const v4u ru = *(const v4u*)(Rb + (size_t)m * MIX + c), ku = *(const v4u*)(K2b + (size_t)m * MIX + c), vu = *(const v4u*)(Vb + (size_t)m * MIX + c), gu = *(const v4u*)(Gb + (size_t)m * MIX + c);
                const float rr[8] = {bf_lo(ru.x), bf_hi(ru.x), bf_lo(ru.y), bf_hi(ru.y), bf_lo(ru.z), bf_hi(ru.z), bf_lo(ru.w), bf_hi(ru.w)};
                const float kk[8] = {bf_lo(ku.x), bf_hi(ku.x), bf_lo(ku.y), bf_hi(ku.y), bf_lo(ku.z), bf_hi(ku.z), bf_lo(ku.w), bf_hi(ku.w)};
                const float vv[8] = {bf_lo(vu.x), bf_hi(vu.x), bf_lo(vu.y), bf_hi(vu.y), bf_lo(vu.z), bf_hi(vu.z), bf_lo(vu.w), bf_hi(vu.w)};
                const float gg[8] = {bf_lo(gu.x), bf_hi(gu.x), bf_lo(gu.y), bf_hi(gu.y), bf_lo(gu.z), bf_hi(gu.z), bf_lo(gu.w), bf_hi(gu.w)};
                const f32x4 rk0 = *(const f32x4*)(rk + c), rk1 = *(const f32x4*)(rk + c + 4), w0 = *(const f32x4*)(lnw + c), w1 = *(const f32x4*)(lnw + c + 4), b0 = *(const f32x4*)(lnb + c), b1 = *(const f32x4*)(lnb + c + 4);
                float bs = 0.f;
#pragma unroll
                for (int i = 0; i < 4; ++i) bs += rr[i] * kk[i] * rk0[i] + rr[4 + i] * kk[4 + i] * rk1[i];
                bs = row8_sum(bs);
                float o[8];
#pragma unroll
                for (int i = 0; i < 4; ++i) { o[i] = (y[i] * rstd * w0[i] + b0[i] + bs * vv[i]) * gg[i]; o[4 + i] = (y[4 + i] * rstd * w1[i] + b1[i] + bs * vv[4 + i]) * gg[4 + i]; }
                *(bf16x8*)(ORP + (size_t)m * D + c) = pack8(o);
            }
        }
        SEAM(ph); ++ph;
        if (IN(ph)) for (int rep_ = 0; rep_ < DUPN(5); ++rep_) { PH_PTRS();
            pg8::Gemm g{ORP, WBR_T, MP, D, D}; pg8::StaticOrder S; S.init(MP, D, G, (int)blockIdx.x);
            EpiMerge E{8, P, H};
            pg8::gemm_phase<EpiMerge, pg8::StaticOrder, true, true>(lds, g, S, E, wave_u);
            SAMPLE_TILES(ORP, WBR_T, D, D, E, (MP / 256) * (D / 256));
        }
        SEAM(ph); ++ph;
        if (IN(ph)) for (int rep_ = 0; rep_ < DUPN(6); ++rep_) { PH_PTRS();
            pg8::Gemm g{H, WOUT_T, MP, D, D}; pg8::StaticOrder S; S.init(MP, D, G, (int)blockIdx.x);
            EpiRes E{0, X, modmix + 2048};
            pg8::gemm_phase<EpiRes, pg8::StaticOrder, true, true>(lds, g, S, E, wave_u);
            SAMPLE_TILES(H, WOUT_T, D, D, E, (MP / 256) * (D / 256));
        }
        SEAM(ph); ++ph;
        if (IN(ph)) for (int rep_ = 0; rep_ < DUPN(7); ++rep_) { PH_PTRS(); PH_IDS();
            const float* nw = ARG(I_NORMMLP) + (size_t)l * D;
            for (int m = gw; m < M; m += NGW) {
                const float* xr = X + (size_t)m * D; const float* mo = modmlp + (size_t)row_seq(m) * MODW;
                f32x4 v[4]; float s = 0.f;
#pragma unroll
                for (int j = 0; j < 4; ++j) { v[j] = *(const f32x4*)(xr + 4 * lane + 256 * j); s += (v[j][0] * v[j][0] + v[j][1] * v[j][1]) + (v[j][2] * v[j][2] + v[j][3] * v[j][3]); }
                const float rstd = 1.0f / sqrtf(wave_sum(s) * (1.0f / D) + 1e-6f);
#pragma unroll
                for (int j = 0; j < 4; ++j) { const int c = 4 * lane + 256 * j; const f32x4 g = *(const f32x4*)(nw + c), sh = *(const f32x4*)(mo + c), sc = *(const f32x4*)(mo + 1024 + c);
                    f32x4 o;
#pragma unroll
                    for (int i = 0; i < 4; ++i) o[i] = v[j][i] * rstd * g[i] * (1.0f + sc[i]) + sh[i];
                    *(v2u*)(H + (size_t)m * D + c) = pack4(o[0], o[1], o[2], o[3]); }
            }
        }
        SEAM(ph); ++ph;
        if (IN(ph)) for (int rep_ = 0; rep_ < DUPN(8); ++rep_) { PH_PTRS();
            pg8::Gemm g{H, WFF1_T, MP, DFF, D}; pg8::StaticOrder S; S.init(MP, DFF, G, (int)blockIdx.x);
            EpiStoreBf16 E{0, P, DFF, 1};
            pg8::gemm_phase<EpiStoreBf16, pg8::StaticOrder, true, true>(lds, g, S, E, wave_u);
            SAMPLE_TILES(H, WFF1_T, DFF, D, E, (MP / 256) * (DFF / 256));
        }
        SEAM(ph); ++ph;
        if (IN(ph)) for (int rep_ = 0; rep_ < DUPN(9); ++rep_) { PH_PTRS();
            pg8::Gemm g{P, WFF2_T, MP, D, DFF}; pg8::StaticOrder S; S.init(MP, D, G, (int)blockIdx.x);
            EpiRes E{0, X, modmlp + 2048};
            pg8::gemm_phase<EpiRes, pg8::StaticOrder, true, true>(lds, g, S, E, wave_u);
            SAMPLE_TILES(P, WFF2_T, D, DFF, E, (MP / 256) * (D / 256));
        }
        SEAM(ph); ++ph;
    }
    if (IN(ph)) for (int rep_ = 0; rep_ < DUPN(12); ++rep_) { PH_PTRS(); PH_IDS();
        const float* nw = ARG(I_NORMF);
        for (int m = gw; m < M; m += NGW) {
            float* xr = X + (size_t)m * D;
            f32x4 v[4]; float s = 0.f;
#pragma unroll
            for (int j = 0; j < 4; ++j) { v[j] = *(const f32x4*)(xr + 4 * lane + 256 * j); s += (v[j][0] * v[j][0] + v[j][1] * v[j][1]) + (v[j][2] * v[j][2] + v[j][3] * v[j][3]); }
            const float rstd = 1.0f / sqrtf(wave_sum(s) * (1.0f / D) + 1e-6f);
#pragma unroll
            for (int j = 0; j < 4; ++j) { const int c = 4 * lane + 256 * j; const f32x4 g = *(const f32x4*)(nw + c); *(f32x4*)(xr + c) = v[j] * rstd * g; }
        }
    }
#undef IN
#undef SEAM
}

constexpr int N_PHASES = 2 + DEPTH * 11 + 1;

extern "C" void kernel_launch(void* const* d_in, const int* in_sizes, int n_in, void* d_out, int out_size, void* d_ws, size_t ws_size, hipStream_t stream) {
    static int grid = 0;
    if (grid == 0) {
        if (n_in != N_IN || (size_t)out_size != O_END || ws_size < WS_END) { fprintf(stderr, "kernel_launch: shape mismatch n_in %d out %d ws %zu\n", n_in, out_size, ws_size); grid = -1; return; }
        int dev = 0, cus = 0, per_cu = 0;
        if (hipGetDevice(&dev) != hipSuccess || hipDeviceGetAttribute(&cus, hipDeviceAttributeMultiprocessorCount, dev) != hipSuccess) { grid = -1; return; }
        if (hipFuncSetAttribute((const void*)mk_fwd, hipFuncAttributeMaxDynamicSharedMemorySize, LDS_BYTES) != hipSuccess) { fprintf(stderr, "kernel_launch: hipFuncSetAttribute failed\n"); grid = -1; return; }
        if (hipOccupancyMaxActiveBlocksPerMultiprocessor(&per_cu, (const void*)mk_fwd, NTHR, LDS_BYTES) != hipSuccess || per_cu < 1) { fprintf(stderr, "kernel_launch: occupancy query says %d\n", per_cu); per_cu = 1; }
        (void)hipGetLastError();
        grid = cus * (per_cu < 1 ? per_cu : 1);
    }
    if (grid < 0) return;
    (void)hipMemsetAsync((char*)d_ws + WS_CTL, 0, CTL_ZERO_BYTES, stream);
    Args a{};
    for (int i = 0; i < N_IN; ++i) a.in[i] = (const float*)d_in[i];
    a.out = (float*)d_out; a.ws = (unsigned char*)d_ws; a.dup = PROBE_DUP;
#if MK_ONE_LAUNCH
    a.ph_lo = 0; a.ph_hi = N_PHASES;
    void* kargs[] = {(void*)&a};
    hipError_t e = hipLaunchCooperativeKernel((const void*)mk_fwd, dim3(grid), dim3(NTHR), kargs, LDS_BYTES, stream);
    if (e != hipSuccess) fprintf(stderr, "kernel_launch: cooperative launch failed: %s (grid %d)\n", hipGetErrorString(e), grid);
#else
    for (int p = 0; p < N_PHASES; ++p) { a.ph_lo = p; a.ph_hi = p + 1; hipLaunchKernelGGL(mk_fwd, dim3(grid), dim3(NTHR), LDS_BYTES, stream, a); }
#endif
}
```

Measured before the change: 4.866 ms.

## Replace prompt WKV scan with chunked MFMA formulation and overlap weight conversion

Rewrites the prompt-sequence RWKV-7 state recurrence as a chunked (16-token) matrix form. Per-chunk decay products, triangular masks and a doubling-style inverse are computed with MFMA, with producer/consumer waves sharing an LDS ring. Weight transposition for the next layer moves into idle blocks during the scan phase, using double-buffered weight workspaces. Decode sequences keep a simplified pipelined per-step scan. The cost is more workspace and LDS, bf16 rounding inside the chunk algebra, and much more complex synchronisation.

```diff
diff --git a/kernel.hip b/kernel.hip
--- a/kernel.hip
+++ b/kernel.hip
@@ -54,12 +54,16 @@
 constexpr size_t WS_G = 380 * MiB;
 constexpr size_t WS_VF = 397 * MiB;
 constexpr size_t WS_Y = 414 * MiB;
-constexpr size_t WS_POOLED = 414 * MiB, WS_XA = 431 * MiB;
-constexpr size_t WS_END = 451 * MiB;
+constexpr size_t WS_POOLED = 451 * MiB, WS_XA = 468 * MiB;
+constexpr size_t WS_WL2 = 414 * MiB;
+constexpr size_t CHK_UNIT = 12544;
+constexpr int CHK_NA = 2842, CHK_NB = 2674, CHK_NC = 2256;
+constexpr size_t WS_CHKC = 451 * MiB;
+constexpr size_t WS_END = 478 * MiB;
 
 constexpr int CW_BAR = 4096;
 
-constexpr int RING_BYTES = 131072, LDSCTL_OFF = RING_BYTES, MISC_OFF = LDSCTL_OFF + 320, LDS_BYTES = 147456;
+constexpr int RING_BYTES = 155648, LDSCTL_OFF = RING_BYTES, MISC_OFF = LDSCTL_OFF + 320, LDS_BYTES = 157696;
 
 typedef __bf16 bf16x2_t __attribute__((ext_vector_type(2)));
 __device__ __forceinline__ unsigned cvt_pk_bf16(float lo, float hi) { f32x2 v = {lo, hi}; bf16x2_t b = __builtin_convertvector(v, bf16x2_t); return __builtin_bit_cast(unsigned, b); }
@@ -506,6 +510,20 @@
     __syncthreads();
 }
 
+__device__ __forceinline__ bf16x8 cl_frag(const f32x4 c) { v4u u; u.x = cvt_pk_bf16(c[0], c[1]); u.y = cvt_pk_bf16(c[2], c[3]); u.z = 0u; u.w = 0u; return __builtin_bit_cast(bf16x8, u); }
+__device__ __forceinline__ bf16x8 cl2_frag(const f32x4 a, const f32x4 b) { v4u u; u.x = cvt_pk_bf16(a[0], a[1]); u.y = cvt_pk_bf16(a[2], a[3]); u.z = cvt_pk_bf16(b[0], b[1]); u.w = cvt_pk_bf16(b[2], b[3]); return __builtin_bit_cast(bf16x8, u); }
+__device__ __forceinline__ bf16x8 sel_frag(int c, int ks, int n, int q) {
+    const int js = 16 * c + n - 32 * ks - 8 * q, d = js >> 1; const unsigned val = 0x3F80u << (16 * (js & 1));
+    v4u u; u.x = d == 0 ? val : 0u; u.y = d == 1 ? val : 0u; u.z = d == 2 ? val : 0u; u.w = d == 3 ? val : 0u; return __builtin_bit_cast(bf16x8, u);
+}
+__device__ __forceinline__ unsigned char* chk_unit_ptr(unsigned char* ws, int u) {
+    if (u < CHK_NA) return ws + WS_H + (size_t)u * CHK_UNIT;
+    u -= CHK_NA; if (u < CHK_NB) return ws + WS_Y + (size_t)u * CHK_UNIT;
+    u -= CHK_NB; if (u < CHK_NC) return ws + WS_CHKC + (size_t)u * CHK_UNIT;
+    u -= CHK_NC; return ws + WS_WIN + (size_t)u * CHK_UNIT;
+}
+#define F4Z ((f32x4){0.f, 0.f, 0.f, 0.f})
+
 struct Args { const float* in[N_IN]; float* out; unsigned char* ws; int ph_lo, ph_hi, dup, pad; };
 
 __device__ __forceinline__ void transpose_item(const float* W, int N, bf16* WT, int ldt, int item, LAS float* scr, int lane) {
@@ -556,7 +574,7 @@
     XcdBarrier bar; bar.bar = ctl + CW_BAR; bar.x = 0; bar.st = nullptr;
     if (hi - lo > 1) bar = xcd_barrier_post(ctl + CW_BAR, MISC + 8, wave_u);
 #define IN(k) (lo <= (k) && (k) < hi)
-#define SEAM(k) do { if (IN(k) && IN((k) + 1)) xcd_barrier(bar, wave_u); } while (0)
+#define SEAM(k) do { if (IN(k) && IN((k) + 1)) { xcd_barrier(bar, wave_u); if (args.dup == 99) xcd_barrier(bar, wave_u); } } while (0)
 #define SAMPLE_TILES(Abuf, Btp, N_, K_, E_, nbig) do { const int nt_ = 16 * ((N_) / 64), rem_ = (nbig) % G; int first_ = 0, cnt_ = G; if (rem_ > 0 && rem_ <= G / 2) { first_ = rem_; cnt_ = G - rem_; } \
         if ((int)blockIdx.x >= first_) sgemm_tiles(lds, Abuf, Btp, N_, K_, E_, (int)blockIdx.x - first_, cnt_, nt_, wave_u); } while (0)
 
@@ -570,8 +588,9 @@
     float* Wd = (float*)(ws + WS_W); \
     bf16* ORP = (bf16*)(ws + WS_ORP); bf16* Gb = (bf16*)(ws + WS_G); bf16* VF = (bf16*)(ws + WS_VF); \
     float* Y = (float*)(ws + WS_Y); \
-    bf16* WIN_T = (bf16*)(ws + WS_WIN); bf16* WBR_T = (bf16*)(ws + WS_WBR); bf16* WOUT_T = (bf16*)(ws + WS_WOUT); bf16* WFF1_T = (bf16*)(ws + WS_WFF1); bf16* WFF2_T = (bf16*)(ws + WS_WFF2); \
-    bf16* WLORA_T = (bf16*)(ws + WS_WSM + SM_LORA); bf16* WPOOL_T = (bf16*)(ws + WS_WSM + SM_POOL); bf16* V12_T = (bf16*)(ws + WS_WSM + SM_V12); \
+    unsigned char* wl = ws + ((l & 1) ? (WS_WL2 - WS_WIN) : 0);                                       \
+    bf16* WIN_T = (bf16*)(wl + WS_WIN); bf16* WBR_T = (bf16*)(wl + WS_WBR); bf16* WOUT_T = (bf16*)(wl + WS_WOUT); bf16* WFF1_T = (bf16*)(wl + WS_WFF1); bf16* WFF2_T = (bf16*)(wl + WS_WFF2); \
+    bf16* WLORA_T = (bf16*)(wl + WS_WSM + SM_LORA); bf16* WPOOL_T = (bf16*)(wl + WS_WSM + SM_POOL); bf16* V12_T = (bf16*)(wl + WS_WSM + SM_V12); \
     bf16* POOLED = (bf16*)(ws + WS_POOLED); bf16* XA = (bf16*)(ws + WS_XA); \
     bf16* ADA_T = P; \
     (void)X; (void)MOD; (void)SC; (void)H; (void)P; (void)Rb; (void)K2b; (void)Vb; (void)KKb; (void)Bb; (void)Wd; (void)ORP; (void)Gb; (void)VF; (void)Y; (void)WIN_T; (void)WBR_T; (void)WOUT_T; (void)WFF1_T; (void)WFF2_T; (void)WLORA_T; (void)WPOOL_T; (void)V12_T; (void)POOLED; (void)XA; (void)ADA_T
@@ -606,32 +625,32 @@
 #define modmix (MOD + (size_t)(2 * l) * 3072)
 #define modmlp (MOD + (size_t)(2 * l + 1) * 3072)
         if (IN(ph)) for (int rep_ = 0; rep_ < DUPN(0); ++rep_) { PH_PTRS(); PH_IDS();
-            constexpr int N_IN_ = (D / 64) * (IN_COLS / 32), N_BR = (MIX / 64) * (D / 32), N_OUT = (D / 64) * (D / 32), N_F1 = (D / 64) * (DFF / 32), N_F2 = (DFF / 64) * (D / 32);
-            constexpr int TOT = N_IN_ + 2 * N_BR + N_OUT + N_F1 + N_F2;
-            for (int it = gw; it < TOT; it += NGW) { int r = it;
-                if (r < N_IN_) { transpose_item(ARG(I_WIN) + (size_t)l * D * IN_COLS, IN_COLS, WIN_T, D, r, scr, lane); continue; } r -= N_IN_;
-                if (r < N_BR) { transpose_item(ARG(I_WBRR) + (size_t)l * MIX * D, D, WBR_T, D, r, scr, lane); continue; } r -= N_BR;
-                if (r < N_BR) { transpose_item(ARG(I_WBRP) + (size_t)l * POOLW * D, D, WBR_T + MIX, D, r, scr, lane); continue; } r -= N_BR;
-                if (r < N_OUT) { transpose_item(ARG(I_WOUT) + (size_t)l * D * D, D, WOUT_T, D, r, scr, lane); continue; } r -= N_OUT;
-                if (r < N_F1) { transpose_item(ARG(I_WFF1) + (size_t)l * D * DFF, DFF, WFF1_T, D, r, scr, lane); continue; } r -= N_F1;
-                transpose_item(ARG(I_WFF2) + (size_t)l * DFF * D, D, WFF2_T, DFF, r, scr, lane);
-            }
-            {
-                const float* w2 = ARG(I_W2) + (size_t)l * 64 * MIX; const float* a2 = ARG(I_A2) + (size_t)l * 64 * MIX; const float* g2 = ARG(I_G2) + (size_t)l * 128 * MIX;
-                const float* pw = ARG(I_POOLW) + (size_t)l * 4 * PGRP * PGRP;
-                const int gt = blockIdx.x * NTHR + tid, GT = G * NTHR;
-                for (int e = gt; e < 1536 * 256; e += GT) { const int n = e >> 8, k = e & 255, ty = n >> 9, nn = n & 511; float v = 0.f;
-                    if (ty == 0) { if (k < 64) v = w2[(size_t)k * MIX + nn]; } else if (ty == 1) { if (k >= 64 && k < 128) v = a2[(size_t)(k - 64) * MIX + nn]; } else { if (k >= 128) v = g2[(size_t)(k - 128) * MIX + nn]; }
-                    WLORA_T[e] = (bf16)(cvt_pk_bf16(v, 0.f) & 0xffffu); }
-                for (int e = gt; e < 512 * 512; e += GT) { const int d = e >> 9, k = e & 511, g = d >> 7; float v = 0.f;
-                    if ((k >> 7) == g) v = pw[((size_t)g * PGRP + (k & 127)) * PGRP + (d & 127)];
-                    WPOOL_T[e] = (bf16)(cvt_pk_bf16(v, 0.f) & 0xffffu); }
-                if (l > 0) { const float* v1 = ARG(I_V1) + (size_t)(l - 1) * MIX * 32; const float* v2 = ARG(I_V2) + (size_t)(l - 1) * 32 * MIX;
-                    for (int e = gt; e < 512 * 512; e += GT) { const int n = e >> 9, k = e & 511; float acc = 0.f;
-#pragma unroll 8
-                        for (int j = 0; j < 32; ++j) acc += v1[(size_t)k * 32 + j] * v2[(size_t)j * MIX + n];
-                        V12_T[e] = (bf16)(cvt_pk_bf16(acc, 0.f) & 0xffffu); } }
-            }
+#define CONVERT_WEIGHTS(LL, VB, NVB) do { const int LL_ = (LL); unsigned char* wl_ = ws + ((LL_ & 1) ? (WS_WL2 - WS_WIN) : 0); \
+            bf16* WIN_T = (bf16*)(wl_ + WS_WIN); bf16* WBR_T = (bf16*)(wl_ + WS_WBR); bf16* WOUT_T = (bf16*)(wl_ + WS_WOUT); bf16* WFF1_T = (bf16*)(wl_ + WS_WFF1); bf16* WFF2_T = (bf16*)(wl_ + WS_WFF2); \
+            bf16* WLORA_T = (bf16*)(wl_ + WS_WSM + SM_LORA); bf16* WPOOL_T = (bf16*)(wl_ + WS_WSM + SM_POOL); bf16* V12_T = (bf16*)(wl_ + WS_WSM + SM_V12); \
+            constexpr int N_IN_ = (D / 64) * (IN_COLS / 32), N_BR = (MIX / 64) * (D / 32), N_OUT = (D / 64) * (D / 32), N_F1 = (D / 64) * (DFF / 32), N_F2 = (DFF / 64) * (D / 32); \
+            constexpr int TOT = N_IN_ + 2 * N_BR + N_OUT + N_F1 + N_F2; \
+            for (int it = (VB) * NWAVES + wave; it < TOT; it += (NVB) * NWAVES) { int r = it; \
+                if (r < N_IN_) { transpose_item(ARG(I_WIN) + (size_t)LL_ * D * IN_COLS, IN_COLS, WIN_T, D, r, scr, lane); continue; } r -= N_IN_; \
+                if (r < N_BR) { transpose_item(ARG(I_WBRR) + (size_t)LL_ * MIX * D, D, WBR_T, D, r, scr, lane); continue; } r -= N_BR; \
+                if (r < N_BR) { transpose_item(ARG(I_WBRP) + (size_t)LL_ * POOLW * D, D, WBR_T + MIX, D, r, scr, lane); continue; } r -= N_BR; \
+                if (r < N_OUT) { transpose_item(ARG(I_WOUT) + (size_t)LL_ * D * D, D, WOUT_T, D, r, scr, lane); continue; } r -= N_OUT; \
+                if (r < N_F1) { transpose_item(ARG(I_WFF1) + (size_t)LL_ * D * DFF, DFF, WFF1_T, D, r, scr, lane); continue; } r -= N_F1; \
+                transpose_item(ARG(I_WFF2) + (size_t)LL_ * DFF * D, D, WFF2_T, DFF, r, scr, lane); } \
+            { const float* w2 = ARG(I_W2) + (size_t)LL_ * 64 * MIX; const float* a2 = ARG(I_A2) + (size_t)LL_ * 64 * MIX; const float* g2 = ARG(I_G2) + (size_t)LL_ * 128 * MIX; \
+              const float* pw = ARG(I_POOLW) + (size_t)LL_ * 4 * PGRP * PGRP; \
+              const int gt = (VB) * NTHR + tid, GT = (NVB) * NTHR; \
+              for (int e = gt; e < 1536 * 256; e += GT) { const int n = e >> 8, k = e & 255, ty = n >> 9, nn = n & 511; float v = 0.f; \
+                  if (ty == 0) { if (k < 64) v = w2[(size_t)k * MIX + nn]; } else if (ty == 1) { if (k >= 64 && k < 128) v = a2[(size_t)(k - 64) * MIX + nn]; } else { if (k >= 128) v = g2[(size_t)(k - 128) * MIX + nn]; } \
+                  WLORA_T[e] = (bf16)(cvt_pk_bf16(v, 0.f) & 0xffffu); } \
+              for (int e = gt; e < 512 * 512; e += GT) { const int d = e >> 9, k = e & 511, g = d >> 7; float v = 0.f; \
+                  if ((k >> 7) == g) v = pw[((size_t)g * PGRP + (k & 127)) * PGRP + (d & 127)]; \
+                  WPOOL_T[e] = (bf16)(cvt_pk_bf16(v, 0.f) & 0xffffu); } \
+              if (LL_ > 0) { const float* v1 = ARG(I_V1) + (size_t)(LL_ - 1) * MIX * 32; const float* v2 = ARG(I_V2) + (size_t)(LL_ - 1) * 32 * MIX; \
+                  for (int e = gt; e < 512 * 512; e += GT) { const int n = e >> 9, k = e & 511; float acc = 0.f; \
+                      _Pragma("unroll 8") for (int j = 0; j < 32; ++j) acc += v1[(size_t)k * 32 + j] * v2[(size_t)j * MIX + n]; \
+                      V12_T[e] = (bf16)(cvt_pk_bf16(acc, 0.f) & 0xffffu); } } } } while (0)
+            if (l == 0) CONVERT_WEIGHTS(0, (int)blockIdx.x, G);
             {
                 bf16* SH0 = (bf16*)(ws + WS_SH0); bf16* PH0 = (bf16*)(ws + WS_PH0);
                 const float* ss = ARG(I_SSHIFT) + (size_t)l * NSEQ_S * RWKV_COLS; const float* sp = ARG(I_SPOOL) + (size_t)l * NSEQ_S * PBUF * POOLW;
@@ -734,43 +753,147 @@
               pg8::gemm_phase<EpiVmix, pg8::StaticOrder, true, true>(lds, g, S, E, wave_u); }
         }
         SEAM(ph); ++ph;
+#define S2F_PROMPT_HEAD() do { \
+            const int seq = (int)blockIdx.x >> 3, hd = (int)blockIdx.x & 7, ln = lane_fresh(), n = ln & 15, q = ln >> 4; \
+            constexpr int NPR = 6, NS = 7, SLOT = 20736, FLG = NS * SLOT, NCH = T_P / 16; \
+            const int mb = seq * T_P; \
+            volatile LAS unsigned* prodc = (volatile LAS unsigned*)(lds + FLG);                  \
+            volatile LAS unsigned* consc = (volatile LAS unsigned*)(lds + FLG + 64);             \
+            if (tid < 32) ((LAS unsigned*)(lds + FLG))[tid] = 0u; \
+            __syncthreads(); \
+            if (wave >= 2) { const int pp = wave - 2;                                            \
+                f32x4 wv_[2][2]; v4u kk_[2], bb_[2], kx_[2], rr_[2]; bf16x8 Vf[2]; \
+                bf16x8 SEL[4][2]; _Pragma("unroll") for (int cc = 0; cc < 4; ++cc) { SEL[cc][0] = sel_frag(cc, 0, n, q); SEL[cc][1] = sel_frag(cc, 1, n, q); } \
+                S2F_LOADIN(pp); \
+                for (int c = pp; c < NCH; c += NPR) { \
+                    LAS unsigned char* sl = lds + (c % NS) * SLOT; \
+                    bf16x8 At[2], Rt[2], Bt[2], Kt[2], Bh[2], Kh[2]; float gmv[2][8]; \
+                    _Pragma("unroll") for (int ks = 0; ks < 2; ++ks) { \
+                        float kk[8], bb[8], kx[8], rr[8]; unpack8(kk_[ks], kk); unpack8(bb_[ks], bb); unpack8(kx_[ks], kx); unpack8(rr_[ks], rr); \
+                        float a_[8], r_[8], b_[8], k_[8], bh_[8], kh_[8]; \
+                        _Pragma("unroll") for (int j = 0; j < 8; ++j) { const float lw = __builtin_amdgcn_logf(wv_[ks][j >> 2][j & 3]);                   \
+                            float L = lw; L += dpp_f<0x111>(L); L += dpp_f<0x112>(L); L += dpp_f<0x114>(L); L += dpp_f<0x118>(L); \
+                            const float Le = row16_sum(lw), eC = __builtin_amdgcn_exp2f(L), gmj = __builtin_amdgcn_exp2f(Le); \
+                            const float eP = __builtin_bit_cast(float, __builtin_amdgcn_update_dpp(0x3F800000, __builtin_bit_cast(int, eC), 0x111, 0xF, 0xF, false));     \
+                            const float eI = __builtin_amdgcn_rcpf(eC), eE = gmj * eI; \
+                            a_[j] = -kk[j] * eP; r_[j] = rr[j] * eC; b_[j] = bb[j] * eI; k_[j] = kx[j] * eI; bh_[j] = bb[j] * eE; kh_[j] = kx[j] * eE; gmv[ks][j] = gmj; } \
+                        At[ks] = pack8(a_); Rt[ks] = pack8(r_); Bt[ks] = pack8(b_); Kt[ks] = pack8(k_); Bh[ks] = pack8(bh_); Kh[ks] = pack8(kh_); } \
+                    const bf16x8 V0 = Vf[0], V1 = Vf[1]; \
+                    if (c + NPR < NCH) S2F_LOADIN(c + NPR);                                       \
+                    __builtin_amdgcn_sched_barrier(0); \
+                    f32x4 Aab_cl = F4Z, Aab_op = F4Z, Aak_op = F4Z, Arb_op = F4Z, Ark_op = F4Z; \
+                    _Pragma("unroll") for (int ks = 0; ks < 2; ++ks) { Aab_cl = MFMA16(At[ks], Bt[ks], Aab_cl); Aab_op = MFMA16(Bt[ks], At[ks], Aab_op); Aak_op = MFMA16(Kt[ks], At[ks], Aak_op); \
+                        Arb_op = MFMA16(Bt[ks], Rt[ks], Arb_op); Ark_op = MFMA16(Kt[ks], Rt[ks], Ark_op); } \
+                    f32x4 Top;                                                                    \
+                    _Pragma("unroll") for (int r = 0; r < 4; ++r) { const int e = 4 * q + r; \
+                        if (!(n < e)) Aab_cl[r] = 0.f; \
+                        if (!(e < n)) { Aab_op[r] = 0.f; Aak_op[r] = 0.f; } \
+                        if (!(e <= n)) { Arb_op[r] = 0.f; Ark_op[r] = 0.f; } \
+                        Top[r] = Aab_op[r] + (e == n ? 1.0f : 0.0f); } \
+                    f32x4 Zw[4], Zu[4], Vc[4], Bc[4], Kc[4]; \
+                    _Pragma("unroll") for (int cc = 0; cc < 4; ++cc) { const bf16x8 s0 = SEL[cc][0], s1 = SEL[cc][1]; \
+                        Zw[cc] = MFMA16(At[1], s1, MFMA16(At[0], s0, F4Z)); Vc[cc] = MFMA16(V1, s1, MFMA16(V0, s0, F4Z)); \
+                        Bc[cc] = MFMA16(Bh[1], s1, MFMA16(Bh[0], s0, F4Z)); Kc[cc] = MFMA16(Kh[1], s1, MFMA16(Kh[0], s0, F4Z)); } \
+                    { const bf16x8 ak = cl_frag(Aak_op); \
+                      _Pragma("unroll") for (int vt = 0; vt < 4; ++vt) Zu[vt] = MFMA16(ak, cl_frag(Vc[vt]), F4Z); } \
+                      \
+                    { const bf16x8 ac = cl_frag(Aab_cl), ao = cl_frag(Aab_op); \
+                      const f32x4 P2o = MFMA16(ac, ao, F4Z), P2c = MFMA16(ao, ac, F4Z); const bf16x8 p2c = cl_frag(P2c), p2o = cl_frag(P2o); \
+                      const f32x4 P4o = MFMA16(p2c, p2o, F4Z), P4c = MFMA16(p2o, p2c, F4Z); const bf16x8 p4c = cl_frag(P4c); \
+                      const f32x4 P8c = MFMA16(cl_frag(P4o), p4c, F4Z); \
+                      Top = MFMA16(p2c, cl_frag(Top), Top); Top = MFMA16(p4c, cl_frag(Top), Top); Top = MFMA16(cl_frag(P8c), cl_frag(Top), Top); \
+                      const bf16x8 tf = cl_frag(Top); \
+                      _Pragma("unroll") for (int cc = 0; cc < 4; ++cc) { Zw[cc] = MFMA16(tf, cl_frag(Zw[cc]), F4Z); Zu[cc] = MFMA16(tf, cl_frag(Zu[cc]), F4Z); } } \
+                      \
+                    if (c >= NS) { const unsigned need = (unsigned)(c - NS + 1); while (consc[0] < need || consc[1] < need) __builtin_amdgcn_s_sleep(1); } \
+                    asm volatile("" ::: "memory"); \
+                    _Pragma("unroll") for (int tp = 0; tp < 4; ++tp) { const bf16x8 bf_ = cl_frag(Bc[tp]); \
+                        const f32x4 m0_ = MFMA16(cl_frag(Zw[0]), bf_, F4Z), m1_ = MFMA16(cl_frag(Zw[1]), bf_, F4Z), m2_ = MFMA16(cl_frag(Zw[2]), bf_, F4Z), m3_ = MFMA16(cl_frag(Zw[3]), bf_, F4Z); \
+                        *(LAS bf16x8*)(sl + (tp * 2 + 0) * 1024 + ln * 16) = cl2_frag(m0_, m1_); *(LAS bf16x8*)(sl + (tp * 2 + 1) * 1024 + ln * 16) = cl2_frag(m2_, m3_); \
+                        *(LAS bf16x8*)(sl + 8192 + tp * 1024 + ln * 16) = cl2_frag(Bc[tp], Kc[tp]); \
+                        *(LAS bf16x8*)(sl + 12288 + tp * 1024 + ln * 16) = cl2_frag(Zu[tp], Vc[tp]); } \
+                    { const bf16x8 rb = cl_frag(Arb_op); f32x4 qT[4]; \
+                      _Pragma("unroll") for (int cc = 0; cc < 4; ++cc) qT[cc] = MFMA16(cl_frag(Zw[cc]), rb, MFMA16(SEL[cc][1], Rt[1], MFMA16(SEL[cc][0], Rt[0], F4Z))); \
+                      *(LAS bf16x8*)(sl + 16384 + ln * 16) = cl2_frag(qT[0], qT[1]); *(LAS bf16x8*)(sl + 16384 + 1024 + ln * 16) = cl2_frag(qT[2], qT[3]); } \
+                    { const bf16x8 rbk = cl2_frag(Arb_op, Ark_op); f32x4 y0[4]; \
+                      _Pragma("unroll") for (int vt = 0; vt < 4; ++vt) y0[vt] = MFMA16(rbk, cl2_frag(Zu[vt], Vc[vt]), F4Z); \
+                      *(LAS bf16x8*)(sl + 18432 + ln * 16) = cl2_frag(y0[0], y0[1]); *(LAS bf16x8*)(sl + 18432 + 1024 + ln * 16) = cl2_frag(y0[2], y0[3]); } \
+                    if (n == 0) { _Pragma("unroll") for (int ks = 0; ks < 2; ++ks) { *(LAS f32x4*)(sl + 20480 + (32 * ks + 8 * q) * 4) = (f32x4){gmv[ks][0], gmv[ks][1], gmv[ks][2], gmv[ks][3]}; \
+                        *(LAS f32x4*)(sl + 20480 + (32 * ks + 8 * q + 4) * 4) = (f32x4){gmv[ks][4], gmv[ks][5], gmv[ks][6], gmv[ks][7]}; } } \
+                    asm volatile("s_waitcnt lgkmcnt(0)" ::: "memory"); \
+                    if (ln == 0) prodc[c % NS] = (unsigned)(c + 1); \
+                } \
+            } else { const int cw = wave;                                                         \
+                f32x4 SA0 = F4Z, SA1 = F4Z, SA2 = F4Z, SA3 = F4Z, SB0 = F4Z, SB1 = F4Z, SB2 = F4Z, SB3 = F4Z; \
+                float* yg = Wd + (size_t)mb * MIX + 64 * hd + 32 * cw + n;                       \
+                for (int c = 0; c < NCH; ++c) { \
+                    const LAS unsigned char* sl = lds + (c % NS) * SLOT; \
+                    while (prodc[c % NS] != (unsigned)(c + 1)) __builtin_amdgcn_s_sleep(1); \
+                    asm volatile("" ::: "memory"); \
+                    const LAS float* gm = (const LAS float*)(sl + 20480); const LAS unsigned char* rdy = sl; \
+                    S2F_SLICE(SA0, SA1, SA2, SA3, 2 * cw, 0); \
+                    S2F_SLICE(SB0, SB1, SB2, SB3, 2 * cw + 1, 16); \
+                    asm volatile("s_waitcnt lgkmcnt(0)" ::: "memory"); \
+                    if (ln == 0) consc[cw] = (unsigned)(c + 1); \
+                } \
+                float* so = out + O_WKP + ((((size_t)l * NSEQ_P + seq) * NH + hd) * HS + 32 * cw + n) * HS + 4 * q; \
+                *(f32x4*)so = SA0; *(f32x4*)(so + 16) = SA1; *(f32x4*)(so + 32) = SA2; *(f32x4*)(so + 48) = SA3; \
+                so += 16 * HS; *(f32x4*)so = SB0; *(f32x4*)(so + 16) = SB1; *(f32x4*)(so + 32) = SB2; *(f32x4*)(so + 48) = SB3; \
+            } \
+            __syncthreads(); } while (0)
+#define S2F_SLICE(T0, T1, T2, T3, vq, yoff) do { \
+            const bf16x8 sf0 = cl2_frag(T0, T1), sf1 = cl2_frag(T2, T3); \
+            const bf16x8 uvf = *(const LAS bf16x8*)(sl + 12288 + (vq) * 1024 + ln * 16); \
+            const f32x4 n0_ = MFMA16(*(const LAS bf16x8*)(sl + 8192 + 0 * 1024 + ln * 16), uvf, F4Z), n1_ = MFMA16(*(const LAS bf16x8*)(sl + 8192 + 1 * 1024 + ln * 16), uvf, F4Z), \
+                        n2_ = MFMA16(*(const LAS bf16x8*)(sl + 8192 + 2 * 1024 + ln * 16), uvf, F4Z), n3_ = MFMA16(*(const LAS bf16x8*)(sl + 8192 + 3 * 1024 + ln * 16), uvf, F4Z); \
+            { const v2u yu = *(const LAS v2u*)(sl + 18432 + ((vq) >> 1) * 1024 + ln * 16 + 8 * ((vq) & 1)); f32x4 ya = (f32x4){bf_lo(yu.x), bf_hi(yu.x), bf_lo(yu.y), bf_hi(yu.y)}; \
+              ya = MFMA16(*(const LAS bf16x8*)(sl + 16384 + ln * 16), sf0, ya); ya = MFMA16(*(const LAS bf16x8*)(sl + 16384 + 1024 + ln * 16), sf1, ya); \
+              _Pragma("unroll") for (int r = 0; r < 4; ++r) yg[(size_t)(c * 16 + 4 * q + r) * MIX + (yoff)] = ya[r]; } \
+            S2_UPD(T0, 0, n0_); S2_UPD(T1, 1, n1_); S2_UPD(T2, 2, n2_); S2_UPD(T3, 3, n3_); } while (0)
+#define S2F_LOADIN(cc) do { const size_t o0_ = (size_t)(mb + (cc) * 16 + n) * MIX + 64 * hd + 8 * q; \
+            _Pragma("unroll") for (int ks = 0; ks < 2; ++ks) { const size_t o_ = o0_ + 32 * ks; wv_[ks][0] = *(const f32x4*)(Wd + o_); wv_[ks][1] = *(const f32x4*)(Wd + o_ + 4); \
+                kk_[ks] = *(const v4u*)(KKb + o_); bb_[ks] = *(const v4u*)(Bb + o_); kx_[ks] = *(const v4u*)(K2b + o_); rr_[ks] = *(const v4u*)(Rb + o_); Vf[ks] = *(const bf16x8*)(Vb + o_); } } while (0)
+#define S2_UPD(SV, tile, NT) do { const f32x4 g4_ = *(const LAS f32x4*)(gm + 16 * (tile) + 4 * q); f32x4 c0_ = g4_ * SV + NT; \
+            c0_ = MFMA16(*(const LAS bf16x8*)(rdy + ((tile) * 2 + 0) * 1024 + ln * 16), sf0, c0_); c0_ = MFMA16(*(const LAS bf16x8*)(rdy + ((tile) * 2 + 1) * 1024 + ln * 16), sf1, c0_); SV = c0_; } while (0)
         if (IN(ph)) for (int rep_ = 0; rep_ < DUPN(3); ++rep_) { PH_PTRS(); PH_IDS();
-            constexpr int SB_F = 5 * 1024 + 256 + 4096;
+            if ((int)blockIdx.x < NSEQ_P * NH) { S2F_PROMPT_HEAD(); if (args.dup == 15) S2F_PROMPT_HEAD(); }
+            else for (int rep2_ = 0; rep2_ < (args.dup == 16 ? 2 : 1); ++rep2_) {
+            constexpr int SB_F = 5 * 512 + 128 + 2048;
+            constexpr int O_KK = 512, O_NB = 1024, O_K = 1536, O_R = 2048, O_V = 2560, O_Y = 2688;
             LAS float* lbase = (LAS float*)lds;
-            constexpr int NITEM = NSEQ * NH * 4;
+            const int first = (int)blockIdx.x - NSEQ_P * NH, stride = G - NSEQ_P * NH, NIT = NSEQ_S * NH * 4;
+            const int nit = first < NIT ? (NIT - first + stride - 1) / stride : 0;
             const bool is_ld = wave >= 4;
             const int rl = lane >> 4, kq = lane & 15, lrow = (wave & 3) * 4 + rl;
             const int j = tid - 256, js = j >> 4, jk = (j & 15) * 4, jr = j & 15;
-            for (int item = blockIdx.x; item < NITEM; item += G) {
-                const int seq = item >> 5, hh = (item >> 2) & 7, qtr = item & 3;
-                const int T = seq < NSEQ_P ? T_P : T_S, mbase = seq < NSEQ_P ? seq * T_P : MP + (seq - NSEQ_P) * T_S;
-                const int CH = T < 16 ? T : 16, nch = T / CH;
-                const int vg = 16 * qtr + lrow;
-                f32x4 S = (f32x4){0.f, 0.f, 0.f, 0.f};
-                if (!is_ld && seq >= NSEQ_P) S = *(const f32x4*)(ARG(I_SWKV) + ((((size_t)l * NSEQ_S + (seq - NSEQ_P)) * NH + hh) * HS + vg) * HS + 4 * kq);
-                f32x4 pw = (f32x4){0.f, 0.f, 0.f, 0.f}; v2u pkk = (v2u){0u, 0u}, pb = pkk, pk = pkk, pr = pkk; unsigned short pv = 0;
-                const bool sact = is_ld && js < CH;
-#define SCAN_LOAD(c0) do { if (sact) { const size_t mm = (size_t)(mbase + (c0) + js) * MIX + 64 * hh; pw = *(const f32x4*)(Wd + mm + jk); pkk = *(const v2u*)(KKb + mm + jk); pb = *(const v2u*)(Bb + mm + jk); \
-                    pk = *(const v2u*)(K2b + mm + jk); pr = *(const v2u*)(Rb + mm + jk); pv = Vb[mm + 16 * qtr + jr]; } } while (0)
-#define SCAN_STORE(bf) do { if (sact) { LAS float* b_ = lbase + (bf) * SB_F; *(LAS f32x4*)(b_ + js * 64 + jk) = pw; *(LAS f32x4*)(b_ + 1024 + js * 64 + jk) = (f32x4){bf_lo(pkk.x), bf_hi(pkk.x), bf_lo(pkk.y), bf_hi(pkk.y)}; \
-                    *(LAS f32x4*)(b_ + 2048 + js * 64 + jk) = (f32x4){-bf_lo(pb.x), -bf_hi(pb.x), -bf_lo(pb.y), -bf_hi(pb.y)}; *(LAS f32x4*)(b_ + 3072 + js * 64 + jk) = (f32x4){bf_lo(pk.x), bf_hi(pk.x), bf_lo(pk.y), bf_hi(pk.y)}; \
-                    *(LAS f32x4*)(b_ + 4096 + js * 64 + jk) = (f32x4){bf_lo(pr.x), bf_hi(pr.x), bf_lo(pr.y), bf_hi(pr.y)}; b_[5120 + js * 16 + jr] = bf_lo((unsigned)pv); } } while (0)
-#define SCAN_YOUT(bf, c0) do { if (sact) { const LAS float* y_ = lbase + (bf) * SB_F + 5376 + js * 256 + jr * 16; const f32x4 a_ = *(const LAS f32x4*)y_, b2_ = *(const LAS f32x4*)(y_ + 4), c_ = *(const LAS f32x4*)(y_ + 8), d_ = *(const LAS f32x4*)(y_ + 12); \
-                    const f32x4 t_ = (a_ + b2_) + (c_ + d_); Y[(size_t)(mbase + (c0) + js) * MIX + 64 * hh + 16 * qtr + jr] = (t_[0] + t_[1]) + (t_[2] + t_[3]); } } while (0)
-                SCAN_LOAD(0);
-                SCAN_STORE(0);
-                if (nch > 1) SCAN_LOAD(CH);
-                __syncthreads();
-                for (int ch = 0; ch < nch; ++ch) {
-                    const int bf = ch & 1;
-                    if (is_ld) {
-                        if (ch + 1 < nch) SCAN_STORE(bf ^ 1);
-                        if (ch + 2 < nch) SCAN_LOAD((ch + 2) * CH);
-                        if (ch > 0) SCAN_YOUT(bf ^ 1, (ch - 1) * CH);
-                    } else {
-                        const LAS float* b_ = lbase + bf * SB_F;
-                        LAS float* yp_ = lbase + bf * SB_F + 5376 + lrow * 16 + kq;
-                        f32x2 Slo = __builtin_shufflevector(S, S, 0, 1), Shi = __builtin_shufflevector(S, S, 2, 3);
+            const bool sact = is_ld && js < T_S;
+            f32x4 pw = F4Z; v2u pkk = (v2u){0u, 0u}, pb = pkk, pk = pkk, pr = pkk; unsigned short pv = 0;
+#define IT_B(k) ((first + (k) * stride) >> 5)
+#define IT_H(k) (((first + (k) * stride) >> 2) & 7)
+#define IT_Q(k) ((first + (k) * stride) & 3)
+#define SM_LOAD(k) do { if (sact) { const size_t mm = (size_t)(MP + IT_B(k) * T_S + js) * MIX + 64 * IT_H(k); pw = *(const f32x4*)(Wd + mm + jk); pkk = *(const v2u*)(KKb + mm + jk); pb = *(const v2u*)(Bb + mm + jk); \
+                pk = *(const v2u*)(K2b + mm + jk); pr = *(const v2u*)(Rb + mm + jk); pv = Vb[mm + 16 * IT_Q(k) + jr]; } } while (0)
+#define SM_STORE(bf) do { if (sact) { LAS float* b_ = lbase + (bf) * SB_F; *(LAS f32x4*)(b_ + js * 64 + jk) = pw; *(LAS f32x4*)(b_ + O_KK + js * 64 + jk) = (f32x4){bf_lo(pkk.x), bf_hi(pkk.x), bf_lo(pkk.y), bf_hi(pkk.y)}; \
+                *(LAS f32x4*)(b_ + O_NB + js * 64 + jk) = (f32x4){-bf_lo(pb.x), -bf_hi(pb.x), -bf_lo(pb.y), -bf_hi(pb.y)}; *(LAS f32x4*)(b_ + O_K + js * 64 + jk) = (f32x4){bf_lo(pk.x), bf_hi(pk.x), bf_lo(pk.y), bf_hi(pk.y)}; \
+                *(LAS f32x4*)(b_ + O_R + js * 64 + jk) = (f32x4){bf_lo(pr.x), bf_hi(pr.x), bf_lo(pr.y), bf_hi(pr.y)}; b_[O_V + js * 16 + jr] = bf_lo((unsigned)pv); } } while (0)
+#define SM_YOUT(bf, k) do { if (sact) { const LAS float* y_ = lbase + (bf) * SB_F + O_Y + js * 256 + jr * 16; const f32x4 a_ = *(const LAS f32x4*)y_, b2_ = *(const LAS f32x4*)(y_ + 4), c_ = *(const LAS f32x4*)(y_ + 8), d_ = *(const LAS f32x4*)(y_ + 12); \
+                const f32x4 t_ = (a_ + b2_) + (c_ + d_); Y[(size_t)(MP + IT_B(k) * T_S + js) * MIX + 64 * IT_H(k) + 16 * IT_Q(k) + jr] = (t_[0] + t_[1]) + (t_[2] + t_[3]); } } while (0)
+#define SM_STATE(k) (ARG(I_SWKV) + ((((size_t)l * NSEQ_S + IT_B(k)) * NH + IT_H(k)) * HS + 16 * IT_Q(k) + lrow) * HS + 4 * kq)
+            f32x4 Snext = F4Z;
+            if (nit > 0) { SM_LOAD(0); SM_STORE(0); if (nit > 1) SM_LOAD(1); if (!is_ld) Snext = *(const f32x4*)SM_STATE(0); }
+            __syncthreads();
+            for (int k = 0; k < nit; ++k) {
+                const int bf = k & 1;
+                if (is_ld) {
+                    if (k + 1 < nit) SM_STORE(bf ^ 1);
+                    if (k + 2 < nit) SM_LOAD(k + 2);
+                    if (k > 0) SM_YOUT(bf ^ 1, k - 1);
+                } else {
+                    f32x4 S = Snext;
+                    if (k + 1 < nit) Snext = *(const f32x4*)SM_STATE(k + 1);
+                    const LAS float* b_ = lbase + bf * SB_F;
+                    LAS float* yp_ = lbase + bf * SB_F + O_Y + lrow * 16 + kq;
+                    f32x2 Slo = __builtin_shufflevector(S, S, 0, 1), Shi = __builtin_shufflevector(S, S, 2, 3);
 #define SCAN_CP(X, s2) { const f32x2 vv2 = (f32x2){vv##X, vv##X}; \
                                 f32x2 dp = Slo * __builtin_shufflevector(kk4##X, kk4##X, 0, 1); dp = Shi * __builtin_shufflevector(kk4##X, kk4##X, 2, 3) + dp; \
                                 const float sa = row16_sum(dp[0] + dp[1]); \
@@ -781,52 +904,46 @@
                                 f32x2 yp = Slo * __builtin_shufflevector(r4##X, r4##X, 0, 1); yp = Shi * __builtin_shufflevector(r4##X, r4##X, 2, 3) + yp; \
                                 yv[s2] = yp[0] + yp[1]; }
 #define SCAN_ALD(X, s) asm volatile("ds_read_b128 %0, %6 offset:%8\n\tds_read_b128 %1, %6 offset:%9\n\tds_read_b128 %2, %6 offset:%10\n\tds_read_b128 %3, %6 offset:%11\n\tds_read_b128 %4, %6 offset:%12\n\tds_read_b32 %5, %7 offset:%13" \
-                                : "=&v"(w4##X), "=&v"(kk4##X), "=&v"(nb4##X), "=&v"(k4##X), "=&v"(r4##X), "=&v"(vv##X) : "v"(a4_), "v"(av_), "n"((s) * 256), "n"(4096 + (s) * 256), "n"(8192 + (s) * 256), "n"(12288 + (s) * 256), "n"(16384 + (s) * 256), "n"(20480 + (s) * 64)); \
+                                : "=&v"(w4##X), "=&v"(kk4##X), "=&v"(nb4##X), "=&v"(k4##X), "=&v"(r4##X), "=&v"(vv##X) : "v"(a4_), "v"(av_), "n"((s) * 256), "n"(O_KK * 4 + (s) * 256), "n"(O_NB * 4 + (s) * 256), "n"(O_K * 4 + (s) * 256), "n"(O_R * 4 + (s) * 256), "n"(O_V * 4 + (s) * 64)); \
                                 __builtin_amdgcn_sched_barrier(0);
 #define SCAN_AW(X) __builtin_amdgcn_sched_barrier(0); asm volatile("s_waitcnt lgkmcnt(0)" : "+v"(w4##X), "+v"(kk4##X), "+v"(nb4##X), "+v"(k4##X), "+v"(r4##X), "+v"(vv##X)); __builtin_amdgcn_sched_barrier(0);
 #define SCAN_PAIR(s) SCAN_ALD(B, (s) + 1) SCAN_CP(A, s) SCAN_AW(B) SCAN_ALD(A, (s) + 2) SCAN_CP(B, (s) + 1) SCAN_AW(A)
-                        float yv[16];
-                        if (CH == 16) {
-                            const unsigned a4_ = (unsigned)(unsigned long long)(b_ + 4 * kq), av_ = (unsigned)(unsigned long long)(b_ + lrow);
-                            f32x4 w4A, kk4A, nb4A, k4A, r4A, w4B, kk4B, nb4B, k4B, r4B; float vvA, vvB;
-                            SCAN_ALD(A, 0) SCAN_AW(A)
-                            SCAN_PAIR(0) SCAN_PAIR(2) SCAN_PAIR(4) SCAN_PAIR(6) SCAN_PAIR(8) SCAN_PAIR(10) SCAN_PAIR(12)
-                            SCAN_ALD(B, 15) SCAN_CP(A, 14) SCAN_AW(B) SCAN_CP(B, 15)
-#pragma unroll
-                            for (int s2 = 0; s2 < 16; ++s2) yp_[s2 * 256] = yv[s2];
-                        } else {
-#pragma unroll
-                            for (int s2 = 0; s2 < 8; ++s2) {
-                                const f32x4 w4Z = *(const LAS f32x4*)(b_ + s2 * 64 + 4 * kq), kk4Z = *(const LAS f32x4*)(b_ + 1024 + s2 * 64 + 4 * kq), nb4Z = *(const LAS f32x4*)(b_ + 2048 + s2 * 64 + 4 * kq),
-                                            k4Z = *(const LAS f32x4*)(b_ + 3072 + s2 * 64 + 4 * kq), r4Z = *(const LAS f32x4*)(b_ + 4096 + s2 * 64 + 4 * kq); const float vvZ = b_[5120 + s2 * 16 + lrow];
-                                SCAN_CP(Z, s2) }
-#pragma unroll
-                            for (int s2 = 0; s2 < 8; ++s2) yp_[s2 * 256] = yv[s2];
-                        }
+                    float yv[8];
+                    { const unsigned a4_ = (unsigned)(unsigned long long)(b_ + 4 * kq), av_ = (unsigned)(unsigned long long)(b_ + lrow);
+                      f32x4 w4A, kk4A, nb4A, k4A, r4A, w4B, kk4B, nb4B, k4B, r4B; float vvA, vvB;
+                      SCAN_ALD(A, 0) SCAN_AW(A)
+                      SCAN_PAIR(0) SCAN_PAIR(2) SCAN_PAIR(4)
+                      SCAN_ALD(B, 7) SCAN_CP(A, 6) SCAN_AW(B) SCAN_CP(B, 7) }
+#pragma unroll
+                    for (int s2 = 0; s2 < 8; ++s2) yp_[s2 * 256] = yv[s2];
 #undef SCAN_ALD
 #undef SCAN_AW
 #undef SCAN_CP
 #undef SCAN_PAIR
-                        S = (f32x4){Slo[0], Slo[1], Shi[0], Shi[1]};
-                    }
-                    __syncthreads();
+                    S = (f32x4){Slo[0], Slo[1], Shi[0], Shi[1]};
+                    *(f32x4*)(out + O_WKS + ((((size_t)l * NSEQ_S + IT_B(k)) * NH + IT_H(k)) * HS + 16 * IT_Q(k) + lrow) * HS + 4 * kq) = S;
                 }
-                if (is_ld) SCAN_YOUT((nch - 1) & 1, (nch - 1) * CH);
-                else { float* so = seq < NSEQ_P ? out + O_WKP + ((((size_t)l * NSEQ_P + seq) * NH + hh) * HS + vg) * HS + 4 * kq
-                                                : out + O_WKS + ((((size_t)l * NSEQ_S + (seq - NSEQ_P)) * NH + hh) * HS + vg) * HS + 4 * kq;
-                    *(f32x4*)so = S; }
                 __syncthreads();
             }
-#undef SCAN_LOAD
-#undef SCAN_STORE
-#undef SCAN_YOUT
+            if (is_ld && nit > 0) SM_YOUT((nit - 1) & 1, nit - 1);
+            __syncthreads();
+            if (l + 1 < DEPTH) CONVERT_WEIGHTS(l + 1, (int)blockIdx.x - NSEQ_P * NH, G - NSEQ_P * NH);
+#undef SM_LOAD
+#undef SM_STORE
+#undef SM_YOUT
+#undef SM_STATE
+#undef IT_B
+#undef IT_H
+#undef IT_Q
+            }
         }
         SEAM(ph); ++ph;
         if (IN(ph)) for (int rep_ = 0; rep_ < DUPN(4); ++rep_) { PH_PTRS(); PH_IDS();
             const float* lnw = ARG(I_LNW) + (size_t)l * MIX; const float* lnb = ARG(I_LNB) + (size_t)l * MIX; const float* rk = ARG(I_RK) + (size_t)l * MIX;
             const int c = 8 * lane;
             for (int m = gw; m < M; m += NGW) {
-                const f32x4 y0 = *(const f32x4*)(Y + (size_t)m * MIX + c), y1 = *(const f32x4*)(Y + (size_t)m * MIX + c + 4);
+                const float* ysrc = m < MP ? Wd : Y;
+                const f32x4 y0 = *(const f32x4*)(ysrc + (size_t)m * MIX + c), y1 = *(const f32x4*)(ysrc + (size_t)m * MIX + c + 4);
                 float y[8] = {y0[0], y0[1], y0[2], y0[3], y1[0], y1[1], y1[2], y1[3]};
                 float s = 0.f;
 #pragma unroll
```

Measured after the change: 4.253 ms. 12.6% less time.
